# Optimization experiments

Hardware: AMD Instinct MI355X
Metric: run time of the kernel (lower is better)

Reference implementation:

```python
"""Hybrid autoregressive decoder trunk with DEPTH interleaved layers.

Even layers use a short gated convolution mixer. Odd layers use a mixture of dilated sliding-window attentions. Every token-mixing sub-layer also carries 4 memory cross-attention heads. All head groups of a layer share one combined input projection and one output projection. Each layer is followed by a ConvFFN channel mixer. Every sub-layer is sandwich RMS-normalised, and the post-norm output is added to the residual.

Inputs:
  x          (BATCH, SEQ, D_MODEL) float32   residual stream
  mem        (BATCH, 256, D_MODEL) float32   fixed memory tokens
  positions  (BATCH, SEQ) int32              token positions for rotary
  plus learned parameters (see setup_inputs).
Output: (BATCH, SEQ, D_MODEL).
"""
import jax, jax.numpy as jnp
from jax import lax

D_MODEL = 4096
BATCH = 1
SEQ = 8192
DEPTH = 2

N_MIXERS = 2
HEAD_DIM = 128
N_GROUP_HEADS = D_MODEL // 256
GROUP_WIDTH = N_GROUP_HEADS * HEAD_DIM
DILATED_GROUPS = ((128, 1), (512, 4), (2048, 16))
BLOCK = 128
CONV_WIDTH = 3 * D_MODEL // 4
SHORT_CONV = 3
MEM_TOKENS = 256
MEM_HEADS = 4
MEM_HEAD_DIM = D_MODEL // 16
MEM_WIDTH = MEM_HEADS * MEM_HEAD_DIM
D_FF = 11008
ROPE_THETA = 10000.0
EPS = 1e-6
NEG_INF = -1e30


def rmsnorm(x, g):
    xf = x.astype(jnp.float32)
    y = xf * lax.rsqrt(jnp.mean(xf * xf, axis=-1, keepdims=True) + EPS)
    return (y * g.astype(jnp.float32)).astype(x.dtype)


def causal_dwconv3(u, w):
    up = jnp.pad(u, ((0, 0), (SHORT_CONV - 1, 0), (0, 0)))
    return w[0] * up[:, :-2] + w[1] * up[:, 1:-1] + w[2] * up[:, 2:]


def rope_tables(positions):
    half = HEAD_DIM // 2
    inv_freq = ROPE_THETA ** (-jnp.arange(half, dtype=jnp.float32) * 2.0 / HEAD_DIM)
    ang = positions.astype(jnp.float32)[..., None] * inv_freq
    return jnp.cos(ang)[:, :, None, None, :], jnp.sin(ang)[:, :, None, None, :]


def apply_rope(t, cos, sin):
    tf = t.astype(jnp.float32)
    t1, t2 = jnp.split(tf, 2, axis=-1)
    return jnp.concatenate([t1 * cos - t2 * sin, t2 * cos + t1 * sin], axis=-1).astype(t.dtype)


def memory_attend(q, mem_k, mem_v):
    B, S, _ = q.shape
    qh = q.reshape(B, S, MEM_HEADS, MEM_HEAD_DIM)
    s = jnp.einsum("bshe,bmhe->bhsm", qh, mem_k, preferred_element_type=jnp.float32) * (MEM_HEAD_DIM ** -0.5)
    p = jax.nn.softmax(s, axis=-1).astype(mem_v.dtype)
    o = jnp.einsum("bhsm,bmhe->bshe", p, mem_v)
    return o.reshape(B, S, MEM_WIDTH)


def dilated_window_attention(q, k, v, dilation, steps):
    """Causal dilated sliding window attention.

    Query t attends keys t, t-d, ..., t-steps*d. Keys are gathered by stride: the sequence is split into d residue classes t = m*d + r. Each class is a causal window of `steps` over m, swept in banded blocks (own block + previous block).

    q,k,v (B,S,H,Dh). Returns o (B,S,H,Dh) and log-sum-exp (B,S,H) in float32.
    """
    B, S, H, Dh = q.shape
    L = S // dilation
    nb = -(-L // BLOCK)
    Lp = nb * BLOCK

    def blocks(t):
        t = t.reshape(B, L, dilation, H, Dh)
        t = jnp.pad(t, ((0, 0), (0, Lp - L), (0, 0), (0, 0), (0, 0)))
        return t.reshape(B, nb, BLOCK, dilation, H, Dh)

    def with_prev(t):
        prev = jnp.pad(t, ((0, 0), (1, 0), (0, 0), (0, 0), (0, 0), (0, 0)))[:, :-1]
        return jnp.concatenate([prev, t], axis=2)

    qb = blocks(q)
    kw = with_prev(blocks(k))
    vw = with_prev(blocks(v))
    s = jnp.einsum("bnqrhe,bnkrhe->bnrhqk", qb, kw, preferred_element_type=jnp.float32) * (Dh ** -0.5)
    qi = jnp.arange(BLOCK)[:, None]
    ki = jnp.arange(2 * BLOCK)[None, :]
    back = BLOCK + qi - ki
    blk = jnp.arange(nb)[:, None, None]
    valid = (back >= 0) & (back <= steps) & ((blk > 0) | (ki >= BLOCK))
    s = jnp.where(valid[None, :, None, None], s, NEG_INF)
    m = jnp.max(s, axis=-1, keepdims=True)
    p = jnp.exp(s - m)
    den = jnp.sum(p, axis=-1, keepdims=True)
    o = jnp.einsum("bnrhqk,bnkrhe->bnqrhe", (p / den).astype(v.dtype), vw)
    lse = (m + jnp.log(den))[..., 0]
    o = o.reshape(B, Lp, dilation, H, Dh)[:, :L].reshape(B, S, H, Dh)
    lse = lse.transpose(0, 1, 4, 2, 3).reshape(B, Lp, dilation, H)[:, :L].reshape(B, S, H)
    return o, lse


def short_conv_mixer(xn, w_in, conv_w, w_out, mem_k, mem_v):
    h = xn @ w_in
    b_gate = h[..., :CONV_WIDTH]
    c_gate = h[..., CONV_WIDTH:2 * CONV_WIDTH]
    u = h[..., 2 * CONV_WIDTH:3 * CONV_WIDTH]
    q_mem = h[..., 3 * CONV_WIDTH:]
    y = b_gate * causal_dwconv3(c_gate * u, conv_w)
    y_mem = memory_attend(q_mem, mem_k, mem_v)
    return jnp.concatenate([y, y_mem], axis=-1) @ w_out


def dilated_attention_mixer(xn, w_in, w_out, cos, sin, mem_k, mem_v):
    B, S, _ = xn.shape
    n_self = len(DILATED_GROUPS) * 3 * GROUP_WIDTH
    h = xn @ w_in
    qkv = h[..., :n_self].reshape(B, S, len(DILATED_GROUPS), 3, N_GROUP_HEADS, HEAD_DIM)
    q = apply_rope(qkv[:, :, :, 0], cos, sin)
    k = apply_rope(qkv[:, :, :, 1], cos, sin)
    v = qkv[:, :, :, 2]
    outs, lses = [], []
    for g, (window, dilation) in enumerate(DILATED_GROUPS):
        o, lse = dilated_window_attention(q[:, :, g], k[:, :, g], v[:, :, g], dilation, window // dilation)
        outs.append(o)
        lses.append(lse)
    alpha = jax.nn.softmax(jnp.stack(lses, axis=0), axis=0)
    merged = jnp.sum(alpha[..., None] * jnp.stack(outs, axis=0).astype(jnp.float32), axis=0)
    merged = merged.astype(xn.dtype).reshape(B, S, GROUP_WIDTH)
    y_mem = memory_attend(h[..., n_self:], mem_k, mem_v)
    return jnp.concatenate([merged, y_mem], axis=-1) @ w_out


def conv_ffn(xn, w_gate, w_up, conv_w, w_down):
    g = causal_dwconv3(xn @ w_gate, conv_w)
    return (jax.nn.silu(g) * (xn @ w_up)) @ w_down


def setup_inputs(seed: int = 0) -> dict:
    key = jax.random.key(seed)
    ks = jax.random.split(key, 20)
    f32 = jnp.float32
    n_a = (DEPTH + 1) // 2
    n_b = DEPTH // 2

    def w(k, shape, fan_in):
        return jax.random.normal(k, shape, f32) * (fan_in ** -0.5)

    def gain(k, shape):
        return 1.0 + 0.02 * jax.random.normal(k, shape, f32)

    x = jax.random.normal(ks[0], (BATCH, SEQ, D_MODEL), f32)
    mem = jax.random.normal(ks[1], (BATCH, MEM_TOKENS, D_MODEL), f32)
    offset = jax.random.randint(ks[2], (BATCH, 1), 0, 4096, dtype=jnp.int32)
    positions = offset + jnp.arange(SEQ, dtype=jnp.int32)[None, :]
    n_attn_in = len(DILATED_GROUPS) * 3 * GROUP_WIDTH + MEM_WIDTH
    return {
        "x": x,
        "mem": mem,
        "positions": positions,
        "g_mem": gain(ks[3], (D_MODEL,)),
        "w_mem_kv": w(ks[4], (D_MODEL, 2 * MEM_WIDTH), D_MODEL),
        "g_mix_pre": gain(ks[5], (DEPTH, D_MODEL)),
        "g_mix_post": gain(ks[6], (DEPTH, D_MODEL)),
        "g_ffn_pre": gain(ks[7], (DEPTH, D_MODEL)),
        "g_ffn_post": gain(ks[8], (DEPTH, D_MODEL)),
        "w_conv_in": w(ks[9], (n_a, D_MODEL, 3 * CONV_WIDTH + MEM_WIDTH), D_MODEL),
        "conv_mix_w": w(ks[10], (n_a, SHORT_CONV, CONV_WIDTH), SHORT_CONV),
        "w_conv_out": w(ks[11], (n_a, CONV_WIDTH + MEM_WIDTH, D_MODEL), CONV_WIDTH + MEM_WIDTH),
        "w_attn_in": w(ks[12], (n_b, D_MODEL, n_attn_in), D_MODEL),
        "w_attn_out": w(ks[13], (n_b, GROUP_WIDTH + MEM_WIDTH, D_MODEL), GROUP_WIDTH + MEM_WIDTH),
        "w_ffn_gate": w(ks[14], (DEPTH, D_MODEL, D_FF), D_MODEL),
        "w_ffn_up": w(ks[15], (DEPTH, D_MODEL, D_FF), D_MODEL),
        "conv_ffn_w": w(ks[16], (DEPTH, SHORT_CONV, D_FF), SHORT_CONV),
        "w_ffn_down": w(ks[17], (DEPTH, D_FF, D_MODEL), D_FF),
    }


def reference(x, mem, positions, g_mem, w_mem_kv, g_mix_pre, g_mix_post, g_ffn_pre, g_ffn_post,
              w_conv_in, conv_mix_w, w_conv_out, w_attn_in, w_attn_out,
              w_ffn_gate, w_ffn_up, conv_ffn_w, w_ffn_down):
    B = x.shape[0]
    kv = (rmsnorm(mem, g_mem) @ w_mem_kv).reshape(B, mem.shape[1], 2, MEM_HEADS, MEM_HEAD_DIM)
    mem_k, mem_v = kv[:, :, 0], kv[:, :, 1]
    cos, sin = rope_tables(positions)
    for i in range(DEPTH):
        j = i // N_MIXERS
        xn = rmsnorm(x, g_mix_pre[i])
        if i % N_MIXERS == 0:
            y = short_conv_mixer(xn, w_conv_in[j], conv_mix_w[j], w_conv_out[j], mem_k, mem_v)
        else:
            y = dilated_attention_mixer(xn, w_attn_in[j], w_attn_out[j], cos, sin, mem_k, mem_v)
        x = x + rmsnorm(y, g_mix_post[i])
        xn = rmsnorm(x, g_ffn_pre[i])
        y = conv_ffn(xn, w_ffn_gate[i], w_ffn_up[i], conv_ffn_w[i], w_ffn_down[i])
        x = x + rmsnorm(y, g_ffn_post[i])
    return x
```

## Files before the change

### kernel.hip

```cpp
#include <hip/hip_runtime.h>
#include <cstdio>
#include <cstdint>

#define LAS __attribute__((address_space(3)))
#define GAS __attribute__((address_space(1)))
typedef unsigned short bf16_t;
typedef short bf16x8 __attribute__((ext_vector_type(8)));
typedef short s16x4 __attribute__((ext_vector_type(4)));
typedef float f32x4 __attribute__((ext_vector_type(4)));
typedef unsigned u32x4 __attribute__((ext_vector_type(4)));
typedef unsigned u32x2 __attribute__((ext_vector_type(2)));

constexpr int SEQ = 8192, DM = 4096, DFF = 11008, CW = 3072, MW = 1024, GW = 2048, NMEM = 256, NHEAD = 16, HDIM = 128;
constexpr int N_CI = 3 * CW + MW;
constexpr int N_AI = 9 * GW + MW;
constexpr int N_GU = 2 * DFF;
constexpr int K_CO = CW + MW;
constexpr int K_AO = GW + MW;
constexpr float EPS = 1e-6f;

#ifndef ONE_LAUNCH
#define ONE_LAUNCH 1
#endif
constexpr int NPHASE = 19;

constexpr size_t MiB = 1u << 20;
constexpr size_t WS_CTL = 0, CTL_ZERO_BYTES = 1 * MiB;
constexpr size_t WS_WKV = 1 * MiB;
constexpr size_t WS_WCI = WS_WKV + 16 * MiB;
constexpr size_t WS_WCO = WS_WCI + 80 * MiB;
constexpr size_t WS_WAI = WS_WCO + 32 * MiB;
constexpr size_t WS_WAO = WS_WAI + 152 * MiB;
constexpr size_t WS_WGU = WS_WAO + 24 * MiB;
constexpr size_t WS_WD  = WS_WGU + 2 * 172 * MiB;
constexpr size_t WS_XN  = WS_WD + 2 * 86 * MiB;
constexpr size_t WS_R   = WS_XN + 64 * MiB;
constexpr size_t WS_S   = WS_R + 344 * MiB;
constexpr size_t WS_MEMN = WS_S + 172 * MiB;
constexpr size_t WS_KV  = WS_MEMN + 2 * MiB;
constexpr size_t WS_COS = WS_KV + 1 * MiB;
constexpr size_t WS_SIN = WS_COS + 2 * MiB;
constexpr size_t WS_LSE = WS_SIN + 2 * MiB;
constexpr size_t WS_END = WS_LSE + 2 * MiB;
constexpr int CW_BAR = 4096;

constexpr int RING_BYTES = 131072;
constexpr int LDSCTL_OFF = 146432;
constexpr int LDS_BYTES = 147456;

__device__ __forceinline__ unsigned cvt_pk_bf16(float lo, float hi) { unsigned r; asm("v_cvt_pk_bf16_f32 %0, %1, %2" : "=v"(r) : "v"(lo), "v"(hi)); return r; }
__device__ __forceinline__ float bf_lo(unsigned w) { return __uint_as_float(w << 16); }
__device__ __forceinline__ float bf_hi(unsigned w) { return __uint_as_float(w & 0xffff0000u); }
__device__ __forceinline__ int fresh_lane() { int l; asm volatile("v_mbcnt_lo_u32_b32 %0, -1, 0\n\tv_mbcnt_hi_u32_b32 %0, -1, %0" : "=v"(l)); return l; }
__device__ __forceinline__ float wave_sum(float v) {
#pragma unroll
    for (int o = 1; o < 64; o <<= 1) v += __shfl_xor(v, o);
    return v;
}

__constant__ float INV_FREQ[64] = {
1.000000000e+00f, 8.659643531e-01f, 7.498942018e-01f, 6.493816376e-01f, 5.623413324e-01f, 4.869675338e-01f, 4.216965139e-01f, 3.651741147e-01f, 3.162277639e-01f, 2.738419771e-01f, 2.371373773e-01f, 2.053525001e-01f, 1.778279394e-01f, 1.539926529e-01f, 1.333521456e-01f, 1.154781953e-01f,
1.000000015e-01f, 8.659642935e-02f, 7.498942316e-02f, 6.493816525e-02f, 5.623413250e-02f, 4.869675264e-02f, 4.216964915e-02f, 3.651741147e-02f, 3.162277490e-02f, 2.738419548e-02f, 2.371373773e-02f, 2.053525113e-02f, 1.778279431e-02f, 1.539926510e-02f, 1.333521400e-02f, 1.154781971e-02f,
9.999999776e-03f, 8.659643121e-03f, 7.498942316e-03f, 6.493816152e-03f, 5.623413250e-03f, 4.869675264e-03f, 4.216964822e-03f, 3.651741194e-03f, 3.162277630e-03f, 2.738419687e-03f, 2.371373819e-03f, 2.053525066e-03f, 1.778279431e-03f, 1.539926510e-03f, 1.333521446e-03f, 1.154782018e-03f,
1.000000047e-03f, 8.659643354e-04f, 7.498941850e-04f, 6.493816036e-04f, 5.623413017e-04f, 4.869675322e-04f, 4.216965172e-04f, 3.651741135e-04f, 3.162277571e-04f, 2.738419571e-04f, 2.371373703e-04f, 2.053525095e-04f, 1.778279402e-04f, 1.539926598e-04f, 1.333521504e-04f, 1.154782003e-04f };

namespace pg8 {
constexpr int BM = 256, BK = 64, HALF = 128, HTB = HALF * BK * 2, STAGE_BYTES = 8 * HTB, NXCD = 8, WGM = 8;
__host__ __device__ __forceinline__ int lds_byte(int r, int c) { const int st = (r >> 4) * 2 + (c >> 5), rr = r & 15, cc = c & 31, ob = rr * 64 + cc * 2; return st * 1024 + (ob ^ (((ob >> 9) & 1) << 5)); }
__host__ __device__ __forceinline__ void stage_rc(int b, int& R, int& C) { const int st = b / 1024, sb = b % 1024, swz = sb ^ (((sb >> 9) & 1) << 5); R = (st >> 1) * 16 + swz / 64; C = (st & 1) * 32 + (swz % 64) / 2; }
__host__ __device__ __forceinline__ int perm32(int rho) { const int n = rho >> 4, i = rho & 15; return 8 * (i >> 2) + 4 * n + (i & 3); }

struct Unit { int pm, pn; };
struct Gemm { const bf16_t* A; const bf16_t* Bt; int K, lda, ldb; };

struct StaticOrder {
    int nM, nN, nwg, G, c;
    __host__ __device__ void init(int M, int N, int G_, int c_) { nM = M / BM; nN = N / BM; nwg = nM * nN; G = G_; c = c_; }
    __host__ __device__ bool next(int i, Unit& u) const {
        const long L = (long)i * G + c; if (L >= nwg) return false;
        int wgid = (int)L; { const int q = nwg / NXCD, r = nwg % NXCD, xcd = wgid % NXCD, off = wgid / NXCD; wgid = (xcd < r ? xcd * (q + 1) : r * (q + 1) + (xcd - r) * q) + off; }
        const int nig = WGM * nN, gid = wgid / nig, fm = gid * WGM, gsz = (nM - fm) < WGM ? (nM - fm) : WGM;
        u.pm = fm + ((wgid % nig) % gsz); u.pn = (wgid % nig) / gsz; return true;
    }
    __device__ __forceinline__ void a_ready(const Unit&) const {}
    __device__ __forceinline__ void done(const Unit&) const {}
};

struct EpiStore {
    static constexpr bool PERM = true, AFTER_DRAIN = false;
    bf16_t* O; int ldc;
    __device__ __forceinline__ void operator()(const f32x4 (&acc)[2][2][4][2], const Unit& u, int wr, int wc, int fr, int fq) const {
        const int row0 = u.pm * BM + wr * 64 + fr, col0 = u.pn * BM + wc * 32 + 8 * fq;
#pragma unroll
        for (int ai = 0; ai < 2; ++ai)
#pragma unroll
            for (int m = 0; m < 4; ++m) { bf16_t* rowp = O + (size_t)(row0 + ai * HALF + m * 16) * ldc + col0;
#pragma unroll
                for (int bj = 0; bj < 2; ++bj) { const f32x4 v0 = acc[ai][bj][m][0], v1 = acc[ai][bj][m][1];
                    u32x4 w; w.x = cvt_pk_bf16(v0[0], v0[1]); w.y = cvt_pk_bf16(v0[2], v0[3]); w.z = cvt_pk_bf16(v1[0], v1[1]); w.w = cvt_pk_bf16(v1[2], v1[3]);
                    *(u32x4*)(rowp + bj * HALF) = w; } }
    }
};
struct EpiRope {
    static constexpr bool PERM = true, AFTER_DRAIN = false;
    bf16_t* O; int ldc; const float* cosT; const float* sinT;
    __device__ __forceinline__ void operator()(const f32x4 (&acc)[2][2][4][2], const Unit& u, int wr, int wc, int fr, int fq) const {
        const int colt = u.pn * BM;
        const bool isqk = (colt < 9 * GW) && ((colt % (3 * GW)) < 2 * GW);
        const int row0 = u.pm * BM + wr * 64 + fr;
        if (!isqk) {
            const int col0 = colt + wc * 32 + 8 * fq;
#pragma unroll
            for (int ai = 0; ai < 2; ++ai)
#pragma unroll
                for (int m = 0; m < 4; ++m) { bf16_t* rowp = O + (size_t)(row0 + ai * HALF + m * 16) * ldc + col0;
#pragma unroll
                    for (int bj = 0; bj < 2; ++bj) { const f32x4 v0 = acc[ai][bj][m][0], v1 = acc[ai][bj][m][1];
                        u32x4 w; w.x = cvt_pk_bf16(v0[0], v0[1]); w.y = cvt_pk_bf16(v0[2], v0[3]); w.z = cvt_pk_bf16(v1[0], v1[1]); w.w = cvt_pk_bf16(v1[2], v1[3]);
                        *(u32x4*)(rowp + bj * HALF) = w; } }
        } else {
            const int x0 = wc * 32 + 8 * fq, hh = x0 >> 6, d0 = x0 & 63;
#pragma unroll
            for (int ai = 0; ai < 2; ++ai)
#pragma unroll
                for (int m = 0; m < 4; ++m) { const int row = row0 + ai * HALF + m * 16;
                    const f32x4 c0 = *(const f32x4*)(cosT + (size_t)row * 64 + d0), c1 = *(const f32x4*)(cosT + (size_t)row * 64 + d0 + 4);
                    const f32x4 s0 = *(const f32x4*)(sinT + (size_t)row * 64 + d0), s1 = *(const f32x4*)(sinT + (size_t)row * 64 + d0 + 4);
                    const f32x4 a0 = acc[ai][0][m][0], a1 = acc[ai][0][m][1], b0 = acc[ai][1][m][0], b1 = acc[ai][1][m][1];
                    const f32x4 o10 = a0 * c0 - b0 * s0, o11 = a1 * c1 - b1 * s1, o20 = b0 * c0 + a0 * s0, o21 = b1 * c1 + a1 * s1;
                    bf16_t* rowp = O + (size_t)row * ldc + colt + 128 * hh + d0;
                    u32x4 w; w.x = cvt_pk_bf16(o10[0], o10[1]); w.y = cvt_pk_bf16(o10[2], o10[3]); w.z = cvt_pk_bf16(o11[0], o11[1]); w.w = cvt_pk_bf16(o11[2], o11[3]);
                    *(u32x4*)(rowp) = w;
                    w.x = cvt_pk_bf16(o20[0], o20[1]); w.y = cvt_pk_bf16(o20[2], o20[3]); w.z = cvt_pk_bf16(o21[0], o21[1]); w.w = cvt_pk_bf16(o21[2], o21[3]);
                    *(u32x4*)(rowp + 64) = w;
                    asm volatile("" ::: "memory"); }
        }
    }
};

template <class Epi, class Sched, bool ALIGN_EPI>
__device__ __forceinline__ void gemm_phase(LAS unsigned char* lds, const Gemm g, const Sched& S, const Epi& E) {
    const int tid = threadIdx.x, wid = __builtin_amdgcn_readfirstlane(tid >> 6), lane = tid & 63, wr = wid >> 2, wc = wid & 3, fr = lane & 15, fq = lane >> 4;
    const int K = g.K, nt = K / BK;
    unsigned voffA[2], voffB[2];
#pragma unroll
    for (int i = 0; i < 2; ++i) { int R, C; stage_rc(tid * 16 + i * 8192, R, C); const int Rb = Epi::PERM ? ((R & ~31) + perm32(R & 31)) : R;
        voffA[i] = (unsigned)(R * g.lda + C) * 2u; voffB[i] = (unsigned)(Rb * g.ldb + C) * 2u; }
    const size_t kstep = (size_t)(BK * 2);
    const size_t hstepA = (size_t)HALF * g.lda * 2, hstepB = (size_t)HALF * g.ldb * 2;
    const size_t tstepA = 2 * hstepA, tstepB = 2 * hstepB;
    const unsigned ldsw = (unsigned)wid * 1024u;
    const int aoff = lds_byte(wr * 64 + fr, fq * 8), boff = lds_byte(wc * 32 + fr, fq * 8);
#define PG8_SA(b, h) (((b) * 2 + (h)) * HTB)
#define PG8_SB(b, h) ((4 + (b) * 2 + (h)) * HTB)
#define PG8_STAGE(bufoff, gbase, voff) do { _Pragma("unroll") for (int _i = 0; _i < 2; ++_i) \
        __builtin_amdgcn_global_load_lds((const unsigned*)((const char*)(gbase) + (voff)[_i]), (LAS unsigned*)(lds + (bufoff) + ldsw + _i * 8192), 16, 0, 0); } while (0)
#define PG8_LDA(dst, b, h) do { _Pragma("unroll") for (int m = 0; m < 4; ++m) _Pragma("unroll") for (int k = 0; k < 2; ++k) dst[m][k] = *(const LAS bf16x8*)(lds + PG8_SA(b, h) + aoff + m * 2048 + k * 1024); } while (0)
#define PG8_LDB(dst, b, h) do { _Pragma("unroll") for (int n = 0; n < 2; ++n) _Pragma("unroll") for (int k = 0; k < 2; ++k) dst[n][k] = *(const LAS bf16x8*)(lds + PG8_SB(b, h) + boff + n * 2048 + k * 1024); } while (0)
#define PG8_MMA(ai, bj, At, Bt) do { __builtin_amdgcn_s_setprio(1); _Pragma("unroll") for (int m = 0; m < 4; ++m) _Pragma("unroll") for (int n = 0; n < 2; ++n) _Pragma("unroll") for (int k = 0; k < 2; ++k) \
        acc[ai][bj][m][n] = __builtin_amdgcn_mfma_f32_16x16x32_bf16(Bt[n][k], At[m][k], acc[ai][bj][m][n], 0, 0, 0); __builtin_amdgcn_s_setprio(0); } while (0)
#define PG8_WAIT_V(n) asm volatile("s_waitcnt vmcnt(" #n ")" ::: "memory")
#define PG8_WAIT_L(n) asm volatile("s_waitcnt lgkmcnt(" #n ")" ::: "memory")
#define PG8_BAR __builtin_amdgcn_s_barrier()
#define PG8_SCHED __builtin_amdgcn_sched_barrier(0)
    Unit cur, nxt; int ui = 0;
    if (!S.next(0, cur)) return;
    f32x4 acc[2][2][4][2];
#pragma unroll
    for (int a = 0; a < 2; ++a)
#pragma unroll
        for (int b = 0; b < 2; ++b)
#pragma unroll
            for (int m = 0; m < 4; ++m)
#pragma unroll
                for (int n = 0; n < 2; ++n) acc[a][b][m][n] = (f32x4){0.f, 0.f, 0.f, 0.f};
    bf16x8 At[4][2], B0[2][2], B1[2][2];
    const char* cA = (const char*)g.A + (size_t)cur.pm * tstepA; const char* cB = (const char*)g.Bt + (size_t)cur.pn * tstepB;
    S.a_ready(cur);
    PG8_STAGE(PG8_SB(0, 0), cB, voffB); PG8_STAGE(PG8_SB(0, 1), cB + hstepB, voffB); PG8_STAGE(PG8_SA(0, 0), cA, voffA); PG8_STAGE(PG8_SA(0, 1), cA + hstepA, voffA);
    if (wr == 1) PG8_BAR;
    PG8_WAIT_V(2); PG8_BAR;
    PG8_STAGE(PG8_SB(1, 0), cB + kstep, voffB); PG8_STAGE(PG8_SA(1, 0), cA + kstep, voffA); PG8_STAGE(PG8_SB(1, 1), cB + hstepB + kstep, voffB);
    PG8_WAIT_V(6); PG8_BAR;
    for (;;) {
        const bool has_next = S.next(ui + 1, nxt);
        const char* nA = has_next ? (const char*)g.A + (size_t)nxt.pm * tstepA : cA; const char* nB = has_next ? (const char*)g.Bt + (size_t)nxt.pn * tstepB : cB;
        for (int t = 0; t < nt; t += 2) {
            const bool last = (t == nt - 2);
            const char* a1 = cA + (size_t)(t + 1) * kstep;
            const char* a2 = last ? nA : cA + (size_t)(t + 2) * kstep; const char* b2 = last ? nB : cB + (size_t)(t + 2) * kstep;
            const char* a3 = a2 + kstep; const char* b3 = b2 + kstep;
            if (last && has_next) S.a_ready(nxt);
            PG8_LDB(B0, 0, 0); PG8_LDB(B1, 0, 1); PG8_SCHED; PG8_LDA(At, 0, 0); PG8_STAGE(PG8_SA(1, 1), a1 + hstepA, voffA);
            PG8_WAIT_V(8); PG8_WAIT_L(0); PG8_BAR; PG8_MMA(0, 0, At, B0); PG8_MMA(0, 1, At, B1); PG8_BAR; PG8_SCHED;
            PG8_LDA(At, 0, 1); PG8_STAGE(PG8_SB(0, 0), b2, voffB); PG8_STAGE(PG8_SB(0, 1), b2 + hstepB, voffB); PG8_STAGE(PG8_SA(0, 0), a2, voffA);
            PG8_WAIT_V(8); PG8_WAIT_L(0); PG8_BAR; PG8_MMA(1, 0, At, B0); PG8_MMA(1, 1, At, B1); PG8_BAR; PG8_SCHED;
            PG8_LDB(B0, 1, 0); PG8_LDB(B1, 1, 1); PG8_SCHED; PG8_LDA(At, 1, 0); PG8_STAGE(PG8_SA(0, 1), a2 + hstepA, voffA);
            PG8_WAIT_V(8); PG8_WAIT_L(0); PG8_BAR; PG8_MMA(0, 0, At, B0); PG8_MMA(0, 1, At, B1); PG8_BAR; PG8_SCHED;
            PG8_LDA(At, 1, 1); PG8_STAGE(PG8_SB(1, 0), b3, voffB); PG8_STAGE(PG8_SB(1, 1), b3 + hstepB, voffB); PG8_STAGE(PG8_SA(1, 0), a3, voffA);
            PG8_WAIT_V(8); PG8_WAIT_L(0); PG8_BAR; PG8_MMA(1, 0, At, B0); PG8_MMA(1, 1, At, B1); PG8_BAR; PG8_SCHED;
        }
        if constexpr (ALIGN_EPI) { if (wr == 0) PG8_BAR; }
        E(acc, cur, wr, wc, fr, fq); S.done(cur);
        if (!has_next) break;
#pragma unroll
        for (int a = 0; a < 2; ++a)
#pragma unroll
            for (int b = 0; b < 2; ++b)
#pragma unroll
                for (int m = 0; m < 4; ++m)
#pragma unroll
                    for (int n = 0; n < 2; ++n) acc[a][b][m][n] = (f32x4){0.f, 0.f, 0.f, 0.f};
        cur = nxt; cA = nA; cB = nB; ++ui;
        if constexpr (ALIGN_EPI) { if (wr == 1) PG8_BAR; }
    }
    PG8_WAIT_V(0);
    if constexpr (!ALIGN_EPI) { if (wr == 0) PG8_BAR; }
    PG8_BAR;
#undef PG8_SA
#undef PG8_SB
#undef PG8_STAGE
#undef PG8_LDA
#undef PG8_LDB
#undef PG8_MMA
#undef PG8_WAIT_V
#undef PG8_WAIT_L
#undef PG8_BAR
#undef PG8_SCHED
}
}

#define XB_TMO      128
#define XB_XCNT(j)  (256  + 64 * (j))
#define XB_XSUB(j)  (1280 + 64 * (j))
#define XB_XGEN(j)  (2304 + 64 * (j))
#define XB_TOP      3328
#define XB_TOPGEN   3392
#define XCD_BAR_WORDS 3456
#define XB_SPIN_CAP (1u << 18)
__device__ __forceinline__ unsigned xb_ld(unsigned* p)              { return __hip_atomic_load(p, __ATOMIC_RELAXED, __HIP_MEMORY_SCOPE_AGENT); }
__device__ __forceinline__ unsigned xb_add(unsigned* p, unsigned v) { return __hip_atomic_fetch_add(p, v, __ATOMIC_RELAXED, __HIP_MEMORY_SCOPE_AGENT); }
__device__ __forceinline__ unsigned xb_xcc_id() { return (unsigned)__builtin_amdgcn_s_getreg((3 << 11) | 20) & 0xFu; }
#define XB_SPIN(cond, bar) do { unsigned _sp = 0; while (cond) { __builtin_amdgcn_s_sleep(1); \
    if ((++_sp & 255u) == 0u) { if (xb_ld(&(bar)[XB_TMO])) break; if (_sp > XB_SPIN_CAP) { atomicAdd(&(bar)[XB_TMO], 1u); break; } } } } while (0)
struct XcdBarrier { unsigned* bar; unsigned x; volatile LAS unsigned* st; };
__device__ __forceinline__ XcdBarrier xcd_barrier_post(unsigned* bar, volatile LAS unsigned* st) {
    XcdBarrier b; b.bar = bar; b.x = xb_xcc_id(); b.st = st;
    if (threadIdx.x == 0) (void)xb_add(&bar[XB_XCNT(b.x)], 1u);
    return b;
}
__device__ __forceinline__ void xcd_barrier_complete(unsigned* bar, unsigned x, unsigned& nloc, unsigned& nx) {
    const unsigned G = gridDim.x * gridDim.y * gridDim.z;
    unsigned sum, cnt, mine, sp = 0u;
    for (;;) {
        sum = 0u; cnt = 0u; mine = 0u;
#pragma unroll
        for (unsigned j = 0; j < 16; ++j) { const unsigned c = xb_ld(&bar[XB_XCNT(j)]); sum += c; cnt += (c > 0u) ? 1u : 0u; mine = (j == x) ? c : mine; }
        if (sum == G) break;
        __builtin_amdgcn_s_sleep(1);
        if ((++sp & 255u) == 0u) { if (xb_ld(&bar[XB_TMO])) break; if (sp > XB_SPIN_CAP) { atomicAdd(&bar[XB_TMO], 1u); break; } }
    }
    nloc = mine > 0u ? mine : 1u; nx = cnt > 0u ? cnt : 1u;
}
__device__ __forceinline__ void xcd_barrier(const XcdBarrier& b) {
    asm volatile("s_waitcnt vmcnt(0)" ::: "memory");
    __syncthreads();
    if (threadIdx.x == 0) {
        unsigned* bar = b.bar;
        __builtin_amdgcn_s_waitcnt(0);
        unsigned nloc = b.st[0], nx = b.st[1];
        if (nloc == 0u) { xcd_barrier_complete(bar, b.x, nloc, nx); b.st[0] = nloc; b.st[1] = nx; }
        const unsigned old = xb_add(&bar[XB_XSUB(b.x)], 1u);
        const unsigned gen = old / nloc;
        if (old + 1u == (gen + 1u) * nloc) {
            __builtin_amdgcn_fence(__ATOMIC_RELEASE, "agent");
            asm volatile("s_waitcnt vmcnt(0)" ::: "memory");
            const unsigned og = xb_add(&bar[XB_TOP], 1u);
            const unsigned tg = og / nx;
            if (og + 1u == (tg + 1u) * nx) xb_add(&bar[XB_TOPGEN], 1u);
            else XB_SPIN(xb_ld(&bar[XB_TOPGEN]) == tg, bar);
            __builtin_amdgcn_fence(__ATOMIC_ACQUIRE, "agent");
            xb_add(&bar[XB_XGEN(b.x)], 1u);
            asm volatile("s_waitcnt vmcnt(0)" ::: "memory");
        } else {
            XB_SPIN(xb_ld(&bar[XB_XGEN(b.x)]) == gen, bar);
            __builtin_amdgcn_fence(__ATOMIC_ACQUIRE, "agent");
            asm volatile("s_waitcnt vmcnt(0)" ::: "memory");
        }
    }
    __syncthreads();
}

template <bool QKPERM>
__device__ __forceinline__ void cvt_matrix(const float* W, int K, int N, bf16_t* WT, int row_off, LAS float* scr, int gw, int ngw, int lane) {
    const int nblk = N / 32, nitems = (K / 64) * nblk;
    for (int item = gw; item < nitems; item += ngw) {
        const int kb = item / nblk, nb = item % nblk, k0 = 64 * kb, n0 = 32 * nb;
#pragma unroll 8
        for (int i = 0; i < 32; ++i) { const int kk = 2 * i + (lane >> 5); scr[kk * 33 + (lane & 31)] = W[(size_t)(k0 + kk) * N + n0 + (lane & 31)]; }
        asm volatile("s_waitcnt lgkmcnt(0)" ::: "memory");
        int d0 = n0;
        if (QKPERM) { if (n0 < 9 * GW && (n0 % (3 * GW)) < 2 * GW) d0 = (n0 & ~0xC0) | ((n0 & 0x40) << 1) | ((n0 & 0x80) >> 1); }
        const int c = lane & 7;
#pragma unroll
        for (int j = 0; j < 4; ++j) { const int n = (lane >> 3) + 8 * j; const LAS float* s = scr + (8 * c) * 33 + n;
            u32x4 o; o.x = cvt_pk_bf16(s[0 * 33], s[1 * 33]); o.y = cvt_pk_bf16(s[2 * 33], s[3 * 33]); o.z = cvt_pk_bf16(s[4 * 33], s[5 * 33]); o.w = cvt_pk_bf16(s[6 * 33], s[7 * 33]);
            *(u32x4*)(WT + (size_t)(row_off + d0 + n) * K + k0 + 8 * c) = o; }
        asm volatile("s_waitcnt lgkmcnt(0)" ::: "memory");
    }
}
__device__ __forceinline__ void rms_row_to_bf16(const float* xrow, const float* g, bf16_t* orow, int) {
    const int lane = fresh_lane();
    const f32x4* xr = (const f32x4*)xrow + lane;
    f32x4 v[16]; float s = 0.f;
#pragma unroll
    for (int j = 0; j < 16; ++j) { v[j] = xr[64 * j]; s += (v[j].x * v[j].x + v[j].y * v[j].y) + (v[j].z * v[j].z + v[j].w * v[j].w); }
    const float rstd = 1.0f / sqrtf(wave_sum(s) * (1.f / DM) + EPS);
    const f32x4* gr = (const f32x4*)g + lane; u32x2* o8 = (u32x2*)orow + lane;
#pragma unroll
    for (int j = 0; j < 16; ++j) { const f32x4 gv = gr[64 * j]; u32x2 w; w.x = cvt_pk_bf16(v[j].x * rstd * gv.x, v[j].y * rstd * gv.y); w.y = cvt_pk_bf16(v[j].z * rstd * gv.z, v[j].w * rstd * gv.w); o8[64 * j] = w; }
}
__device__ __forceinline__ void norm_res_row(const float* xsrc, const bf16_t* yrow, const float* gpost, const float* gpre, float* xout, bf16_t* xn, int) {
    const int lane = fresh_lane();
    const u32x2* yr = (const u32x2*)yrow + lane; f32x4 y[16]; float s = 0.f;
#pragma unroll
    for (int j = 0; j < 16; ++j) { const u32x2 w = yr[64 * j]; y[j] = (f32x4){bf_lo(w.x), bf_hi(w.x), bf_lo(w.y), bf_hi(w.y)}; s += (y[j].x * y[j].x + y[j].y * y[j].y) + (y[j].z * y[j].z + y[j].w * y[j].w); }
    const float rstd = 1.0f / sqrtf(wave_sum(s) * (1.f / DM) + EPS);
    const f32x4* xr = (const f32x4*)xsrc + lane; const f32x4* gp = (const f32x4*)gpost + lane; f32x4* xo = (f32x4*)xout + lane; float s2 = 0.f;
#pragma unroll
    for (int j = 0; j < 16; ++j) { const f32x4 xv = xr[64 * j], gv = gp[64 * j]; y[j] = xv + y[j] * rstd * gv; xo[64 * j] = y[j]; s2 += (y[j].x * y[j].x + y[j].y * y[j].y) + (y[j].z * y[j].z + y[j].w * y[j].w); }
    if (xn) {
        const float rstd2 = 1.0f / sqrtf(wave_sum(s2) * (1.f / DM) + EPS);
        const f32x4* gr = (const f32x4*)gpre + lane; u32x2* o8 = (u32x2*)xn + lane;
#pragma unroll
        for (int j = 0; j < 16; ++j) { const f32x4 gv = gr[64 * j]; u32x2 w; w.x = cvt_pk_bf16(y[j].x * rstd2 * gv.x, y[j].y * rstd2 * gv.y); w.y = cvt_pk_bf16(y[j].z * rstd2 * gv.z, y[j].w * rstd2 * gv.w); o8[64 * j] = w; }
    }
}
__device__ __forceinline__ void unpack8(const u32x4 w, float (&f)[8]) { f[0] = bf_lo(w.x); f[1] = bf_hi(w.x); f[2] = bf_lo(w.y); f[3] = bf_hi(w.y); f[4] = bf_lo(w.z); f[5] = bf_hi(w.z); f[6] = bf_lo(w.w); f[7] = bf_hi(w.w); }
__device__ __forceinline__ u32x4 pack8f(const float (&f)[8]) { u32x4 w; w.x = cvt_pk_bf16(f[0], f[1]); w.y = cvt_pk_bf16(f[2], f[3]); w.z = cvt_pk_bf16(f[4], f[5]); w.w = cvt_pk_bf16(f[6], f[7]); return w; }

__device__ __forceinline__ void conv_gate_phase(const bf16_t* H, const float* cw  , bf16_t* A2  , int gtid, int nthreads) {
    constexpr int RB = 32, NCG = CW / 8, NIT = (SEQ / RB) * NCG;
    for (int it = gtid; it < NIT; it += nthreads) {
        const int cg = it % NCG, rb = it / NCG, c0 = cg * 8, t0 = rb * RB;
        float w0[8], w1[8], w2[8], m2[8], m1[8];
#pragma unroll
        for (int i = 0; i < 8; ++i) { w0[i] = cw[c0 + i]; w1[i] = cw[CW + c0 + i]; w2[i] = cw[2 * CW + c0 + i]; m2[i] = 0.f; m1[i] = 0.f; }
        if (t0 >= 2) {
            float a[8], b[8];
            unpack8(*(const u32x4*)(H + (size_t)(t0 - 2) * N_CI + CW + c0), a); unpack8(*(const u32x4*)(H + (size_t)(t0 - 2) * N_CI + 2 * CW + c0), b);
#pragma unroll
            for (int i = 0; i < 8; ++i) m2[i] = a[i] * b[i];
            unpack8(*(const u32x4*)(H + (size_t)(t0 - 1) * N_CI + CW + c0), a); unpack8(*(const u32x4*)(H + (size_t)(t0 - 1) * N_CI + 2 * CW + c0), b);
#pragma unroll
            for (int i = 0; i < 8; ++i) m1[i] = a[i] * b[i];
        }
#pragma unroll 4
        for (int r = 0; r < RB; ++r) {
            const bf16_t* hr = H + (size_t)(t0 + r) * N_CI + c0;
            float bg[8], cgt[8], uu[8], o[8];
            unpack8(*(const u32x4*)(hr), bg); unpack8(*(const u32x4*)(hr + CW), cgt); unpack8(*(const u32x4*)(hr + 2 * CW), uu);
#pragma unroll
            for (int i = 0; i < 8; ++i) { const float cu = cgt[i] * uu[i]; o[i] = bg[i] * (w0[i] * m2[i] + w1[i] * m1[i] + w2[i] * cu); m2[i] = m1[i]; m1[i] = cu; }
            *(u32x4*)(A2 + (size_t)(t0 + r) * K_CO + c0) = pack8f(o);
        }
    }
}
__device__ __forceinline__ void ffn_act_phase(const bf16_t* GU, const float* cw  , bf16_t* ACT  , int gtid, int nthreads) {
    constexpr int RB = 32, NCG = DFF / 8, NIT = (SEQ / RB) * NCG;
    for (int it = gtid; it < NIT; it += nthreads) {
        const int cg = it % NCG, rb = it / NCG, c0 = cg * 8, t0 = rb * RB;
        float w0[8], w1[8], w2[8], m2[8], m1[8];
#pragma unroll
        for (int i = 0; i < 8; ++i) { w0[i] = cw[c0 + i]; w1[i] = cw[DFF + c0 + i]; w2[i] = cw[2 * DFF + c0 + i]; m2[i] = 0.f; m1[i] = 0.f; }
        if (t0 >= 2) { unpack8(*(const u32x4*)(GU + (size_t)(t0 - 2) * N_GU + c0), m2); unpack8(*(const u32x4*)(GU + (size_t)(t0 - 1) * N_GU + c0), m1); }
#pragma unroll 4
        for (int r = 0; r < RB; ++r) {
            const bf16_t* hr = GU + (size_t)(t0 + r) * N_GU + c0;
            float gg[8], uu[8], o[8];
            unpack8(*(const u32x4*)(hr), gg); unpack8(*(const u32x4*)(hr + DFF), uu);
#pragma unroll
            for (int i = 0; i < 8; ++i) { const float gc = w0[i] * m2[i] + w1[i] * m1[i] + w2[i] * gg[i]; const float sg = gc / (1.0f + __expf(-gc)); o[i] = sg * uu[i]; m2[i] = m1[i]; m1[i] = gg[i]; }
            *(u32x4*)(ACT + (size_t)(t0 + r) * DFF + c0) = pack8f(o);
        }
    }
}
__device__ __forceinline__ void merge_phase(const bf16_t* OG  , const float* LSE  , bf16_t* A2  , int gtid, int nthreads) {
    constexpr int NIT = SEQ * (GW / 8);
    for (int it = gtid; it < NIT; it += nthreads) {
        const int ch = it % (GW / 8), t = it / (GW / 8), hd = ch >> 4;
        const float l0 = LSE[(size_t)(0 * 16 + hd) * SEQ + t];
        const float l1 = LSE[(size_t)(1 * 16 + hd) * SEQ + (t & 3) * (SEQ / 4) + (t >> 2)];
        const float l2 = LSE[(size_t)(2 * 16 + hd) * SEQ + (t & 15) * (SEQ / 16) + (t >> 4)];
        const float mx = fmaxf(l0, fmaxf(l1, l2));
        const float e0 = __expf(l0 - mx), e1 = __expf(l1 - mx), e2 = __expf(l2 - mx), inv = 1.0f / (e0 + e1 + e2);
        float a[8], b[8], c[8], o[8];
        unpack8(*(const u32x4*)(OG + (size_t)t * GW + ch * 8), a); unpack8(*(const u32x4*)(OG + (size_t)(SEQ + t) * GW + ch * 8), b); unpack8(*(const u32x4*)(OG + (size_t)(2 * SEQ + t) * GW + ch * 8), c);
#pragma unroll
        for (int i = 0; i < 8; ++i) o[i] = (e0 * a[i] + e1 * b[i] + e2 * c[i]) * inv;
        *(u32x4*)(A2 + (size_t)t * K_AO + ch * 8) = pack8f(o);
    }
}

template <int HD, int STR>
__device__ __forceinline__ void attn_load_tile(LAS unsigned char* dst, const bf16_t* src, long stride, int valid_from, int tid) {
    constexpr int CPR = HD / 8, PER = 256 * CPR / 512;
    u32x4 v[PER];
#pragma unroll
    for (int j = 0; j < PER; ++j) { const int idx = tid + 512 * j, row = idx / CPR, ch = idx % CPR;
        v[j] = (u32x4){0u, 0u, 0u, 0u}; if (row >= valid_from) v[j] = *(const u32x4*)(src + (long)row * stride + ch * 8); }
#pragma unroll
    for (int j = 0; j < PER; ++j) { const int idx = tid + 512 * j, row = idx / CPR, ch = idx % CPR; *(LAS u32x4*)(dst + row * STR + ch * 16) = v[j]; }
}
template <int HD, int NT, bool DIL>
__device__ __forceinline__ void attn_unit(LAS unsigned char* lds, const bf16_t* Qp, long qstride, const bf16_t* Kp, const bf16_t* Vp, long kvstride, int valid_from,
                                          bf16_t* Op, long ostride, float* lsep, float scale) {
    constexpr int KSTR = HD * 2 + 16, VSTR = HD * 2 + 32, NC = (NT + 1) / 2, NDT = HD / 16, NQC = HD / 32;
    constexpr bool BOTH = (256 * KSTR + 256 * VSTR) <= LDSCTL_OFF;
    const int tid = threadIdx.x, w = __builtin_amdgcn_readfirstlane(tid >> 6), lane = tid & 63, lq = lane & 15, g4 = lane >> 4;
    LAS unsigned char* Kl = lds; LAS unsigned char* Vl = BOTH ? lds + 256 * KSTR : lds;
    __syncthreads();
    attn_load_tile<HD, KSTR>(Kl, Kp, kvstride, valid_from, tid);
    if (BOTH) attn_load_tile<HD, VSTR>(Vl, Vp, kvstride, valid_from, tid);
    bf16x8 qf[NQC];
#pragma unroll
    for (int c = 0; c < NQC; ++c) qf[c] = *(const bf16x8*)(Qp + (long)(16 * w + lq) * qstride + 32 * c + 8 * g4);
    __syncthreads();
    const int jt0 = DIL ? w : 0;
    f32x4 s[NT];
#pragma unroll
    for (int j = 0; j < NT; ++j) { s[j] = (f32x4){0.f, 0.f, 0.f, 0.f}; const LAS unsigned char* kr = Kl + (16 * (jt0 + j) + lq) * KSTR + 16 * g4;
#pragma unroll
        for (int c = 0; c < NQC; ++c) { const bf16x8 kf = *(const LAS bf16x8*)(kr + 64 * c); s[j] = __builtin_amdgcn_mfma_f32_16x16x32_bf16(kf, qf[c], s[j], 0, 0, 0); } }
    if (!BOTH) { __syncthreads(); attn_load_tile<HD, VSTR>(Vl, Vp, kvstride, valid_from, tid); }
    const float NEG = -__builtin_inff();
    float mx = NEG;
    const int qi = 16 * w + lq;
#pragma unroll
    for (int j = 0; j < NT; ++j)
#pragma unroll
        for (int e = 0; e < 4; ++e) { if (DIL) { const int kr = 16 * (jt0 + j) + 4 * g4 + e; const bool ok = (kr >= qi) && (kr <= qi + 128) && (kr >= valid_from); s[j][e] = ok ? s[j][e] : NEG; } mx = fmaxf(mx, s[j][e]); }
    mx = fmaxf(mx, __shfl_xor(mx, 16)); mx = fmaxf(mx, __shfl_xor(mx, 32));
    const float c2 = scale * 1.4426950408889634f, mb = -mx * c2; float sum = 0.f;
#pragma unroll
    for (int j = 0; j < NT; ++j)
#pragma unroll
        for (int e = 0; e < 4; ++e) { const float p = __builtin_amdgcn_exp2f(fmaf(s[j][e], c2, mb)); s[j][e] = p; sum += p; }
    sum += __shfl_xor(sum, 16); sum += __shfl_xor(sum, 32);
    const float inv = 1.0f / sum;
    bf16x8 pf[NC];
#pragma unroll
    for (int cc = 0; cc < NC; ++cc) { u32x4 wv; wv.x = cvt_pk_bf16(s[2 * cc][0], s[2 * cc][1]); wv.y = cvt_pk_bf16(s[2 * cc][2], s[2 * cc][3]);
        if (2 * cc + 1 < NT) { wv.z = cvt_pk_bf16(s[(2 * cc + 1) % NT][0], s[(2 * cc + 1) % NT][1]); wv.w = cvt_pk_bf16(s[(2 * cc + 1) % NT][2], s[(2 * cc + 1) % NT][3]); } else { wv.z = 0u; wv.w = 0u; }
        pf[cc] = __builtin_bit_cast(bf16x8, wv); }
    if (!BOTH) __syncthreads();
    f32x4 o[NDT];
#pragma unroll
    for (int dt = 0; dt < NDT; ++dt) o[dt] = (f32x4){0.f, 0.f, 0.f, 0.f};
    const unsigned vbase = (unsigned)(size_t)Vl + (unsigned)((16 * jt0 + 4 * g4 + (lq >> 2)) * VSTR + (lq & 3) * 8);
#pragma unroll
    for (int cc = 0; cc < NC; ++cc) {
        const unsigned va = vbase + (unsigned)(cc * 32 * VSTR);
        constexpr int T1OFF = 16 * VSTR;
        const bool has1 = (2 * cc + 1 < NT);
#pragma unroll
        for (int d4 = 0; d4 < NDT; d4 += 4) {
            s16x4 a0, a1, a2, a3, b0, b1, b2, b3;
#define TRRD(dst, addr, off) asm volatile("ds_read_b64_tr_b16 %0, %1 offset:%2" : "=&v"(dst) : "v"(addr), "i"(off) : "memory")
            if (has1) {
                TRRD(a0, va, (d4 + 0) * 32); TRRD(b0, va, (d4 + 0) * 32 + T1OFF); TRRD(a1, va, (d4 + 1) * 32); TRRD(b1, va, (d4 + 1) * 32 + T1OFF);
                TRRD(a2, va, (d4 + 2) * 32); TRRD(b2, va, (d4 + 2) * 32 + T1OFF); TRRD(a3, va, (d4 + 3) * 32); TRRD(b3, va, (d4 + 3) * 32 + T1OFF);
            } else {
                TRRD(a0, va, (d4 + 0) * 32); TRRD(b0, va, (d4 + 0) * 32); TRRD(a1, va, (d4 + 1) * 32); TRRD(b1, va, (d4 + 1) * 32);
                TRRD(a2, va, (d4 + 2) * 32); TRRD(b2, va, (d4 + 2) * 32); TRRD(a3, va, (d4 + 3) * 32); TRRD(b3, va, (d4 + 3) * 32);
            }
#undef TRRD
            asm volatile("s_waitcnt lgkmcnt(0)" ::: "memory"); __builtin_amdgcn_sched_barrier(0);
            o[d4 + 0] = __builtin_amdgcn_mfma_f32_16x16x32_bf16((bf16x8){a0[0], a0[1], a0[2], a0[3], b0[0], b0[1], b0[2], b0[3]}, pf[cc], o[d4 + 0], 0, 0, 0);
            o[d4 + 1] = __builtin_amdgcn_mfma_f32_16x16x32_bf16((bf16x8){a1[0], a1[1], a1[2], a1[3], b1[0], b1[1], b1[2], b1[3]}, pf[cc], o[d4 + 1], 0, 0, 0);
            o[d4 + 2] = __builtin_amdgcn_mfma_f32_16x16x32_bf16((bf16x8){a2[0], a2[1], a2[2], a2[3], b2[0], b2[1], b2[2], b2[3]}, pf[cc], o[d4 + 2], 0, 0, 0);
            o[d4 + 3] = __builtin_amdgcn_mfma_f32_16x16x32_bf16((bf16x8){a3[0], a3[1], a3[2], a3[3], b3[0], b3[1], b3[2], b3[3]}, pf[cc], o[d4 + 3], 0, 0, 0);
        }
    }
    bf16_t* orow = Op + (long)qi * ostride + 4 * g4;
#pragma unroll
    for (int dt = 0; dt < NDT; ++dt) { u32x2 wv; wv.x = cvt_pk_bf16(o[dt][0] * inv, o[dt][1] * inv); wv.y = cvt_pk_bf16(o[dt][2] * inv, o[dt][3] * inv); *(u32x2*)(orow + 16 * dt) = wv; }
    if (lsep && g4 == 0) lsep[qi] = mx * scale + __logf(sum);
}

struct Args {
    const float* x; const float* mem; const int* pos; const float* g_mem; const float* w_mem_kv; const float* g_mix_pre; const float* g_mix_post; const float* g_ffn_pre; const float* g_ffn_post;
    const float* w_conv_in; const float* conv_mix_w; const float* w_conv_out; const float* w_attn_in; const float* w_attn_out; const float* w_ffn_gate; const float* w_ffn_up; const float* conv_ffn_w; const float* w_ffn_down;
    float* out; unsigned char* ws; int ph_lo, ph_hi;
};

__global__ void __launch_bounds__(512, 2) fwd_kernel(Args a) {
    extern __shared__ __attribute__((aligned(16))) unsigned char lds_raw[];
    LAS unsigned char* lds = (LAS unsigned char*)lds_raw;
    volatile LAS unsigned* MISC = (volatile LAS unsigned*)(lds + LDSCTL_OFF);
    const int tid = threadIdx.x, lane = tid & 63, wave = __builtin_amdgcn_readfirstlane(tid >> 6);
    const int G = gridDim.x, bx = blockIdx.x;
    const int gtid = bx * 512 + tid, nthreads = G * 512, gw = bx * 8 + wave, ngw = G * 8;
    unsigned char* ws = a.ws;
    unsigned* ctl = (unsigned*)(ws + WS_CTL);
    bf16_t* WKV = (bf16_t*)(ws + WS_WKV); bf16_t* WCI = (bf16_t*)(ws + WS_WCI); bf16_t* WCO = (bf16_t*)(ws + WS_WCO); bf16_t* WAI = (bf16_t*)(ws + WS_WAI); bf16_t* WAO = (bf16_t*)(ws + WS_WAO);
    bf16_t* WGU = (bf16_t*)(ws + WS_WGU); bf16_t* WD = (bf16_t*)(ws + WS_WD);
    bf16_t* XN = (bf16_t*)(ws + WS_XN); bf16_t* H = (bf16_t*)(ws + WS_R); bf16_t* GU = (bf16_t*)(ws + WS_R); bf16_t* Y = (bf16_t*)(ws + WS_R);
    bf16_t* ACT = (bf16_t*)(ws + WS_S); bf16_t* A2 = (bf16_t*)(ws + WS_S); bf16_t* OG = (bf16_t*)(ws + WS_S + 64 * MiB);
    bf16_t* MEMN = (bf16_t*)(ws + WS_MEMN); bf16_t* KV = (bf16_t*)(ws + WS_KV); float* COS = (float*)(ws + WS_COS); float* SIN = (float*)(ws + WS_SIN); float* LSE = (float*)(ws + WS_LSE);

    for (int u = tid; u < (LDS_BYTES - LDSCTL_OFF) / 4; u += 512) ((LAS unsigned*)(lds + LDSCTL_OFF))[u] = 0u;
    __syncthreads();
    XcdBarrier bar; bar.bar = ctl + CW_BAR; bar.x = 0; bar.st = nullptr;
    if (ONE_LAUNCH) bar = xcd_barrier_post(ctl + CW_BAR, MISC + 8);
    const int lo = a.ph_lo, hi = a.ph_hi;
#define IN(k) (lo <= (k) && (k) < hi)
#define SEAM(k) do { if (IN(k) && IN((k) + 1)) xcd_barrier(bar); } while (0)
    constexpr size_t SZ_GU = (size_t)N_GU * DM, SZ_D = (size_t)DM * DFF;

    if (IN(0)) {
        LAS float* scr = (LAS float*)(lds + wave * 16384);
        cvt_matrix<false>(a.w_mem_kv, DM, 2 * MW, WKV, 0, scr, gw, ngw, lane);
        for (int m = gw; m < NMEM; m += ngw) rms_row_to_bf16(a.mem + (size_t)m * DM, a.g_mem, MEMN + (size_t)m * DM, lane);
        for (int m = gw; m < SEQ; m += ngw) rms_row_to_bf16(a.x + (size_t)m * DM, a.g_mix_pre, XN + (size_t)m * DM, lane);
        for (int idx = gtid; idx < SEQ * 64; idx += nthreads) { const int t = idx >> 6, i = idx & 63;
            const float ang = (float)a.pos[t] * INV_FREQ[i];
            const double kq = rint((double)ang * 0.15915494309189535); double r = fma(-kq, 6.283185307179586, (double)ang); r = fma(-kq, 2.4492935982947064e-16, r);
            const float rf = (float)r; COS[idx] = cosf(rf); SIN[idx] = sinf(rf); }
    }
    SEAM(0);
    if (IN(1)) {
        if (bx < 8) {
            pg8::Gemm g{MEMN, WKV, DM, DM, DM}; pg8::StaticOrder S; S.init(NMEM, 2 * MW, 8, bx);
            pg8::EpiStore E{KV, 2 * MW};
            pg8::gemm_phase<pg8::EpiStore, pg8::StaticOrder, true>(lds, g, S, E);
        } else {
            LAS float* scr = (LAS float*)(lds + wave * 16384);
            const int cw_ = (bx - 8) * 8 + wave, ncw = (G - 8) * 8;
            cvt_matrix<false>(a.w_conv_in, DM, N_CI, WCI, 0, scr, cw_, ncw, lane);
            cvt_matrix<false>(a.w_conv_out, K_CO, DM, WCO, 0, scr, cw_, ncw, lane);
            cvt_matrix<false>(a.w_ffn_gate, DM, DFF, WGU, 0, scr, cw_, ncw, lane);
            cvt_matrix<false>(a.w_ffn_up, DM, DFF, WGU, DFF, scr, cw_, ncw, lane);
            cvt_matrix<false>(a.w_ffn_down, DFF, DM, WD, 0, scr, cw_, ncw, lane);
            cvt_matrix<true>(a.w_attn_in, DM, N_AI, WAI, 0, scr, cw_, ncw, lane);
            cvt_matrix<false>(a.w_attn_out, K_AO, DM, WAO, 0, scr, cw_, ncw, lane);
            cvt_matrix<false>(a.w_ffn_gate + SZ_D, DM, DFF, WGU + SZ_GU, 0, scr, cw_, ncw, lane);
            cvt_matrix<false>(a.w_ffn_up + SZ_D, DM, DFF, WGU + SZ_GU, DFF, scr, cw_, ncw, lane);
            cvt_matrix<false>(a.w_ffn_down + SZ_D, DFF, DM, WD + SZ_D, 0, scr, cw_, ncw, lane);
        }
    }
    SEAM(1);
    if (IN(2)) {
        pg8::Gemm g{XN, WCI, DM, DM, DM}; pg8::StaticOrder S; S.init(SEQ, N_CI, G, bx);
        pg8::EpiStore E{H, N_CI};
        pg8::gemm_phase<pg8::EpiStore, pg8::StaticOrder, true>(lds, g, S, E);
    }
    SEAM(2);
    if (IN(3)) {
        for (int u = bx; u < 4 * (SEQ / 128); u += G) { const int hd = u / (SEQ / 128), qb = u % (SEQ / 128);
            attn_unit<256, 16, false>(lds, H + (size_t)(128 * qb) * N_CI + 3 * CW + 256 * hd, N_CI, KV + 256 * hd, KV + MW + 256 * hd, 2 * MW, 0,
                                      A2 + (size_t)(128 * qb) * K_CO + CW + 256 * hd, K_CO, nullptr, 0.0625f); }
        conv_gate_phase(H, a.conv_mix_w, A2, gtid, nthreads);
    }
    SEAM(3);
    if (IN(4)) {
        pg8::Gemm g{A2, WCO, K_CO, K_CO, K_CO}; pg8::StaticOrder S; S.init(SEQ, DM, G, bx);
        pg8::EpiStore E{Y, DM};
        pg8::gemm_phase<pg8::EpiStore, pg8::StaticOrder, true>(lds, g, S, E);
    }
    SEAM(4);
    if (IN(5)) { for (int m = gw; m < SEQ; m += ngw) norm_res_row(a.x + (size_t)m * DM, Y + (size_t)m * DM, a.g_mix_post, a.g_ffn_pre, a.out + (size_t)m * DM, XN + (size_t)m * DM, lane); }
    SEAM(5);
    if (IN(6)) {
        pg8::Gemm g{XN, WGU, DM, DM, DM}; pg8::StaticOrder S; S.init(SEQ, N_GU, G, bx);
        pg8::EpiStore E{GU, N_GU};
        pg8::gemm_phase<pg8::EpiStore, pg8::StaticOrder, true>(lds, g, S, E);
    }
    SEAM(6);
    if (IN(7)) ffn_act_phase(GU, a.conv_ffn_w, ACT, gtid, nthreads);
    SEAM(7);
    if (IN(8)) {
        pg8::Gemm g{ACT, WD, DFF, DFF, DFF}; pg8::StaticOrder S; S.init(SEQ, DM, G, bx);
        pg8::EpiStore E{Y, DM};
        pg8::gemm_phase<pg8::EpiStore, pg8::StaticOrder, true>(lds, g, S, E);
    }
    SEAM(8);
    if (IN(9)) { for (int m = gw; m < SEQ; m += ngw) norm_res_row(a.out + (size_t)m * DM, Y + (size_t)m * DM, a.g_ffn_post, a.g_mix_pre + DM, a.out + (size_t)m * DM, XN + (size_t)m * DM, lane); }
    SEAM(9);
    if (IN(10)) {
        pg8::Gemm g{XN, WAI, DM, DM, DM}; pg8::StaticOrder S; S.init(SEQ, N_AI, G, bx);
        pg8::EpiRope E{H, N_AI, COS, SIN};
        pg8::gemm_phase<pg8::EpiRope, pg8::StaticOrder, true>(lds, g, S, E);
    }
    SEAM(10);
    if (IN(11)) {
        for (int u = bx; u < 3 * 16 * 64; u += G) {
            const int grp = u >> 10, rem = u & 1023, hd = rem >> 6, blk = rem & 63;
            const int dsh = 2 * grp, d = 1 << dsh, nbr = 64 >> dsh, r = blk / nbr, nb = blk % nbr;
            const long ts = (long)d * N_AI;
            const bf16_t* base = H + (size_t)r * N_AI + grp * (3 * GW) + hd * HDIM;
            const long p0 = 128L * nb;
            attn_unit<128, 9, true>(lds, base + p0 * ts, ts, base + GW + (p0 - 128) * ts, base + 2 * GW + (p0 - 128) * ts, ts, nb == 0 ? 128 : 0,
                                    OG + ((size_t)grp * SEQ + r) * GW + hd * HDIM + p0 * (long)d * GW, (long)d * GW,
                                    LSE + (size_t)(grp * 16 + hd) * SEQ + (size_t)r * (SEQ >> dsh) + p0, 0.08838834764831845f);
        }
        for (int u = bx; u < 4 * (SEQ / 128); u += G) { const int hd = u / (SEQ / 128), qb = u % (SEQ / 128);
            attn_unit<256, 16, false>(lds, H + (size_t)(128 * qb) * N_AI + 9 * GW + 256 * hd, N_AI, KV + 256 * hd, KV + MW + 256 * hd, 2 * MW, 0,
                                      A2 + (size_t)(128 * qb) * K_AO + GW + 256 * hd, K_AO, nullptr, 0.0625f); }
    }
    SEAM(11);
    if (IN(12)) merge_phase(OG, LSE, A2, gtid, nthreads);
    SEAM(12);
    if (IN(13)) {
        pg8::Gemm g{A2, WAO, K_AO, K_AO, K_AO}; pg8::StaticOrder S; S.init(SEQ, DM, G, bx);
        pg8::EpiStore E{Y, DM};
        pg8::gemm_phase<pg8::EpiStore, pg8::StaticOrder, true>(lds, g, S, E);
    }
    SEAM(13);
    if (IN(14)) { for (int m = gw; m < SEQ; m += ngw) norm_res_row(a.out + (size_t)m * DM, Y + (size_t)m * DM, a.g_mix_post + DM, a.g_ffn_pre + DM, a.out + (size_t)m * DM, XN + (size_t)m * DM, lane); }
    SEAM(14);
    if (IN(15)) {
        pg8::Gemm g{XN, WGU + SZ_GU, DM, DM, DM}; pg8::StaticOrder S; S.init(SEQ, N_GU, G, bx);
        pg8::EpiStore E{GU, N_GU};
        pg8::gemm_phase<pg8::EpiStore, pg8::StaticOrder, true>(lds, g, S, E);
    }
    SEAM(15);
    if (IN(16)) ffn_act_phase(GU, a.conv_ffn_w + 3 * DFF, ACT, gtid, nthreads);
    SEAM(16);
    if (IN(17)) {
        pg8::Gemm g{ACT, WD + SZ_D, DFF, DFF, DFF}; pg8::StaticOrder S; S.init(SEQ, DM, G, bx);
        pg8::EpiStore E{Y, DM};
        pg8::gemm_phase<pg8::EpiStore, pg8::StaticOrder, true>(lds, g, S, E);
    }
    SEAM(17);
    if (IN(18)) { for (int m = gw; m < SEQ; m += ngw) norm_res_row(a.out + (size_t)m * DM, Y + (size_t)m * DM, a.g_ffn_post + DM, nullptr, a.out + (size_t)m * DM, nullptr, lane); }
#undef IN
#undef SEAM
}

extern "C" void kernel_launch(void* const* d_in, const int* in_sizes, int n_in, void* d_out, int out_size, void* d_ws, size_t ws_size, hipStream_t stream) {
    static int grid = 0;
    if (grid == 0) {
        if (n_in != 18 || in_sizes[0] != SEQ * DM || out_size != SEQ * DM || ws_size < WS_END) { fprintf(stderr, "kernel_launch: unexpected shapes (n_in %d, in0 %d, out %d, ws %zu < %zu?)\n", n_in, n_in > 0 ? in_sizes[0] : -1, out_size, ws_size, (size_t)WS_END); grid = -1; return; }
        int dev = 0, cus = 0;
        if (hipGetDevice(&dev) != hipSuccess || hipDeviceGetAttribute(&cus, hipDeviceAttributeMultiprocessorCount, dev) != hipSuccess) { grid = -1; return; }
        if (hipFuncSetAttribute((const void*)fwd_kernel, hipFuncAttributeMaxDynamicSharedMemorySize, LDS_BYTES) != hipSuccess) { fprintf(stderr, "kernel_launch: hipFuncSetAttribute failed\n"); grid = -1; return; }
        int per_cu = 0;
        if (hipOccupancyMaxActiveBlocksPerMultiprocessor(&per_cu, (const void*)fwd_kernel, 512, LDS_BYTES) != hipSuccess || per_cu < 1) fprintf(stderr, "kernel_launch: occupancy query says %d\n", per_cu);
        (void)hipGetLastError();
        grid = cus;
        if (grid < 16) { fprintf(stderr, "kernel_launch: needs >= 16 CUs\n"); grid = -1; return; }
    }
    if (grid < 0) return;
    (void)hipMemsetAsync((char*)d_ws + WS_CTL, 0, CTL_ZERO_BYTES, stream);
    Args a{};
    a.x = (const float*)d_in[0]; a.mem = (const float*)d_in[1]; a.pos = (const int*)d_in[2]; a.g_mem = (const float*)d_in[3]; a.w_mem_kv = (const float*)d_in[4];
    a.g_mix_pre = (const float*)d_in[5]; a.g_mix_post = (const float*)d_in[6]; a.g_ffn_pre = (const float*)d_in[7]; a.g_ffn_post = (const float*)d_in[8];
    a.w_conv_in = (const float*)d_in[9]; a.conv_mix_w = (const float*)d_in[10]; a.w_conv_out = (const float*)d_in[11]; a.w_attn_in = (const float*)d_in[12]; a.w_attn_out = (const float*)d_in[13];
    a.w_ffn_gate = (const float*)d_in[14]; a.w_ffn_up = (const float*)d_in[15]; a.conv_ffn_w = (const float*)d_in[16]; a.w_ffn_down = (const float*)d_in[17];
    a.out = (float*)d_out; a.ws = (unsigned char*)d_ws;
#if ONE_LAUNCH
    a.ph_lo = 0; a.ph_hi = NPHASE;
    hipLaunchKernelGGL(fwd_kernel, dim3(grid), dim3(512), LDS_BYTES, stream, a);
#else
    for (int p = 0; p < NPHASE; ++p) { a.ph_lo = p; a.ph_hi = p + 1; hipLaunchKernelGGL(fwd_kernel, dim3(grid), dim3(512), LDS_BYTES, stream, a); }
#endif
}
```

Measured before the change: 6.907 ms.

## Fuse FFN causal conv and SiLU gating into gate/up GEMM epilogue

Interleaves the gate and up weight columns so each 256-wide GEMM tile holds matching gate and up channels. The epilogue then applies the causal depthwise conv (using DPP lane rotations and an LDS halo exchange between waves), SiLU and the up multiply, writing ACT directly instead of a bf16 GU buffer. The first two rows of each 256-row tile depend on the previous tile, so their raw values and halo values go to fp32 scratch and a small fix-up phase recomputes them. This removes the full GU write and reread plus the separate activation pass, at the cost of a heavier epilogue, an extra barrier, and added probe code that is off by default.

New measurement: 6.759 ms. 2.1% less time.

```diff
diff --git a/kernel.hip b/kernel.hip
--- a/kernel.hip
+++ b/kernel.hip
@@ -41,7 +41,10 @@
 constexpr size_t WS_COS = WS_KV + 1 * MiB;
 constexpr size_t WS_SIN = WS_COS + 2 * MiB;
 constexpr size_t WS_LSE = WS_SIN + 2 * MiB;
-constexpr size_t WS_END = WS_LSE + 2 * MiB;
+constexpr size_t WS_HALOG = WS_LSE + 2 * MiB;
+constexpr size_t WS_FIRSTG = WS_HALOG + 3 * MiB;
+constexpr size_t WS_FIRSTU = WS_FIRSTG + 3 * MiB;
+constexpr size_t WS_END = WS_FIRSTU + 3 * MiB;
 constexpr int CW_BAR = 4096;
 
 constexpr int RING_BYTES = 131072;
@@ -52,6 +55,7 @@
 __device__ __forceinline__ float bf_lo(unsigned w) { return __uint_as_float(w << 16); }
 __device__ __forceinline__ float bf_hi(unsigned w) { return __uint_as_float(w & 0xffff0000u); }
 __device__ __forceinline__ int fresh_lane() { int l; asm volatile("v_mbcnt_lo_u32_b32 %0, -1, 0\n\tv_mbcnt_hi_u32_b32 %0, -1, %0" : "=v"(l)); return l; }
+__device__ __forceinline__ int fresh_tid() { int t = threadIdx.x; asm volatile("" : "+v"(t)); return t; }
 __device__ __forceinline__ float wave_sum(float v) {
 #pragma unroll
     for (int o = 1; o < 64; o <<= 1) v += __shfl_xor(v, o);
@@ -71,6 +75,10 @@
 __host__ __device__ __forceinline__ int perm32(int rho) { const int n = rho >> 4, i = rho & 15; return 8 * (i >> 2) + 4 * n + (i & 3); }
 
 struct Unit { int pm, pn; };
+struct SameTileOrder { int n;
+    __device__ bool next(int i, Unit& u) const { if (i >= n) return false; u.pm = 0; u.pn = 0; return true; }
+    __device__ __forceinline__ void a_ready(const Unit&) const {}
+    __device__ __forceinline__ void done(const Unit&) const {} };
 struct Gemm { const bf16_t* A; const bf16_t* Bt; int K, lda, ldb; };
 
 struct StaticOrder {
@@ -138,9 +146,72 @@
     }
 };
 
+
+__device__ __forceinline__ float dpp_ror1(float v) { return __builtin_bit_cast(float, __builtin_amdgcn_update_dpp(0, __builtin_bit_cast(int, v), 0x121, 0xf, 0xf, false)); }
+__device__ __forceinline__ float dpp_ror2(float v) { return __builtin_bit_cast(float, __builtin_amdgcn_update_dpp(0, __builtin_bit_cast(int, v), 0x122, 0xf, 0xf, false)); }
+struct EpiFfn {
+    static constexpr bool PERM = true, AFTER_DRAIN = false;
+    bf16_t* ACT; const float* cw; float* HALOG; float* FIRSTG; float* FIRSTU; LAS unsigned char* xl;
+    __device__ __forceinline__ void operator()(const f32x4 (&acc)[2][2][4][2], const Unit& u, int wr, int wc, int fr, int fq) const {
+        const int ch0 = u.pn * 128 + wc * 32 + 8 * fq;
+        LAS f32x4* hl = (LAS f32x4*)xl;
+        if (fr >= 14) {
+#pragma unroll
+            for (int ai = 0; ai < 2; ++ai) { const int idx = ((((ai * 2 + wr) * 4 + wc) * 2 + (fr - 14)) * 4 + fq) * 2; hl[idx] = acc[ai][0][3][0]; hl[idx + 1] = acc[ai][0][3][1]; }
+        }
+        float w0[8], w1[8], w2[8];
+        { const f32x4 a0 = *(const f32x4*)(cw + ch0), a1 = *(const f32x4*)(cw + ch0 + 4), b0 = *(const f32x4*)(cw + DFF + ch0), b1 = *(const f32x4*)(cw + DFF + ch0 + 4), c0 = *(const f32x4*)(cw + 2 * DFF + ch0), c1 = *(const f32x4*)(cw + 2 * DFF + ch0 + 4);
+#pragma unroll
+          for (int i = 0; i < 4; ++i) { w0[i] = a0[i]; w0[4 + i] = a1[i]; w1[i] = b0[i]; w1[4 + i] = b1[i]; w2[i] = c0[i]; w2[4 + i] = c1[i]; } }
+        asm volatile("s_waitcnt lgkmcnt(0)" ::: "memory"); __builtin_amdgcn_s_barrier(); asm volatile("" ::: "memory");
+#pragma unroll
+        for (int ai = 0; ai < 2; ++ai) {
+            const bool ext = (wr == 0 && ai == 0);
+            float x14[8], x15[8];
+            if (ext) {
+#pragma unroll
+                for (int i = 0; i < 8; ++i) { x14[i] = 0.f; x15[i] = 0.f; }
+            } else {
+                const int sai = (wr == 1) ? ai : 0, swr = (wr == 1) ? 0 : 1;
+                const int b = ((((sai * 2 + swr) * 4 + wc) * 2) * 4 + fq) * 2;
+                const f32x4 p0 = hl[b], p1 = hl[b + 1], q0 = hl[b + 8], q1 = hl[b + 9];
+#pragma unroll
+                for (int i = 0; i < 4; ++i) { x14[i] = p0[i]; x14[4 + i] = p1[i]; x15[i] = q0[i]; x15[4 + i] = q1[i]; }
+            }
+            float r1p[8], r2p[8];
+#pragma unroll
+            for (int i = 0; i < 8; ++i) { r1p[i] = x15[i]; r2p[i] = (fr == 0) ? x14[i] : x15[i]; }
+#pragma unroll
+            for (int m = 0; m < 4; ++m) {
+                float cur[8], up[8], o[8];
+#pragma unroll
+                for (int i = 0; i < 4; ++i) { cur[i] = acc[ai][0][m][0][i]; cur[4 + i] = acc[ai][0][m][1][i]; up[i] = acc[ai][1][m][0][i]; up[4 + i] = acc[ai][1][m][1][i]; }
+                const int row = u.pm * BM + ai * HALF + wr * 64 + m * 16 + fr;
+#pragma unroll
+                for (int i = 0; i < 8; ++i) {
+                    const float r1 = dpp_ror1(cur[i]), r2 = dpp_ror2(cur[i]);
+                    const float p1 = (fr >= 1) ? r1 : r1p[i], p2 = (fr >= 2) ? r2 : r2p[i];
+                    const float g = w0[i] * p2 + w1[i] * p1 + w2[i] * cur[i];
+                    o[i] = g / (1.0f + __expf(-g)) * up[i];
+                    r1p[i] = r1; r2p[i] = r2;
+                }
+                const bool first2 = ext && m == 0 && fr < 2 && u.pm > 0;
+                if (!first2) {
+                    u32x4 w; w.x = cvt_pk_bf16(o[0], o[1]); w.y = cvt_pk_bf16(o[2], o[3]); w.z = cvt_pk_bf16(o[4], o[5]); w.w = cvt_pk_bf16(o[6], o[7]);
+                    *(u32x4*)(ACT + (size_t)row * DFF + ch0) = w;
+                } else {
+                    float* fg = FIRSTG + (size_t)(u.pm * 2 + fr) * DFF + ch0; float* fu = FIRSTU + (size_t)(u.pm * 2 + fr) * DFF + ch0;
+                    *(f32x4*)fg = acc[ai][0][m][0]; *(f32x4*)(fg + 4) = acc[ai][0][m][1]; *(f32x4*)fu = acc[ai][1][m][0]; *(f32x4*)(fu + 4) = acc[ai][1][m][1];
+                }
+                if (ai == 1 && wr == 1 && m == 3 && fr >= 14) { float* hg = HALOG + (size_t)(u.pm * 2 + fr - 14) * DFF + ch0; *(f32x4*)hg = acc[ai][0][m][0]; *(f32x4*)(hg + 4) = acc[ai][0][m][1]; }
+            }
+        }
+    }
+};
+
 template <class Epi, class Sched, bool ALIGN_EPI>
 __device__ __forceinline__ void gemm_phase(LAS unsigned char* lds, const Gemm g, const Sched& S, const Epi& E) {
-    const int tid = threadIdx.x, wid = __builtin_amdgcn_readfirstlane(tid >> 6), lane = tid & 63, wr = wid >> 2, wc = wid & 3, fr = lane & 15, fq = lane >> 4;
+    const int tid = fresh_tid(), wid = __builtin_amdgcn_readfirstlane(tid >> 6), lane = tid & 63, wr = wid >> 2, wc = wid & 3, fr = lane & 15, fq = lane >> 4;
     const int K = g.K, nt = K / BK;
     unsigned voffA[2], voffB[2];
 #pragma unroll
@@ -291,8 +362,9 @@
     __syncthreads();
 }
 
-template <bool QKPERM>
-__device__ __forceinline__ void cvt_matrix(const float* W, int K, int N, bf16_t* WT, int row_off, LAS float* scr, int gw, int ngw, int lane) {
+template <int MODE  >
+__device__ __forceinline__ void cvt_matrix(const float* W, int K, int N, bf16_t* WT, int row_off, LAS float* scr, int gw, int ngw, int) {
+    const int lane = fresh_lane();
     const int nblk = N / 32, nitems = (K / 64) * nblk;
     for (int item = gw; item < nitems; item += ngw) {
         const int kb = item / nblk, nb = item % nblk, k0 = 64 * kb, n0 = 32 * nb;
@@ -300,7 +372,9 @@
         for (int i = 0; i < 32; ++i) { const int kk = 2 * i + (lane >> 5); scr[kk * 33 + (lane & 31)] = W[(size_t)(k0 + kk) * N + n0 + (lane & 31)]; }
         asm volatile("s_waitcnt lgkmcnt(0)" ::: "memory");
         int d0 = n0;
-        if (QKPERM) { if (n0 < 9 * GW && (n0 % (3 * GW)) < 2 * GW) d0 = (n0 & ~0xC0) | ((n0 & 0x40) << 1) | ((n0 & 0x80) >> 1); }
+        if (MODE == 1) { if (n0 < 9 * GW && (n0 % (3 * GW)) < 2 * GW) d0 = (n0 & ~0xC0) | ((n0 & 0x40) << 1) | ((n0 & 0x80) >> 1); }
+        if (MODE == 2) d0 = (n0 >> 7) * 256 + (n0 & 127);
+        if (MODE == 3) d0 = (n0 >> 7) * 256 + 128 + (n0 & 127);
         const int c = lane & 7;
 #pragma unroll
         for (int j = 0; j < 4; ++j) { const int n = (lane >> 3) + 8 * j; const LAS float* s = scr + (8 * c) * 33 + n;
@@ -341,6 +415,7 @@
 
 __device__ __forceinline__ void conv_gate_phase(const bf16_t* H, const float* cw  , bf16_t* A2  , int gtid, int nthreads) {
     constexpr int RB = 32, NCG = CW / 8, NIT = (SEQ / RB) * NCG;
+    asm volatile("" : "+v"(gtid));
     for (int it = gtid; it < NIT; it += nthreads) {
         const int cg = it % NCG, rb = it / NCG, c0 = cg * 8, t0 = rb * RB;
         float w0[8], w1[8], w2[8], m2[8], m1[8];
@@ -366,27 +441,26 @@
         }
     }
 }
-__device__ __forceinline__ void ffn_act_phase(const bf16_t* GU, const float* cw  , bf16_t* ACT  , int gtid, int nthreads) {
-    constexpr int RB = 32, NCG = DFF / 8, NIT = (SEQ / RB) * NCG;
+__device__ __forceinline__ void ffn_fix_phase(const float* HALOG, const float* FIRSTG, const float* FIRSTU, const float* cw, bf16_t* ACT, int gtid, int nthreads) {
+    constexpr int NC4 = DFF / 4, NIT = 31 * NC4;
+    asm volatile("" : "+v"(gtid));
     for (int it = gtid; it < NIT; it += nthreads) {
-        const int cg = it % NCG, rb = it / NCG, c0 = cg * 8, t0 = rb * RB;
-        float w0[8], w1[8], w2[8], m2[8], m1[8];
-#pragma unroll
-        for (int i = 0; i < 8; ++i) { w0[i] = cw[c0 + i]; w1[i] = cw[DFF + c0 + i]; w2[i] = cw[2 * DFF + c0 + i]; m2[i] = 0.f; m1[i] = 0.f; }
-        if (t0 >= 2) { unpack8(*(const u32x4*)(GU + (size_t)(t0 - 2) * N_GU + c0), m2); unpack8(*(const u32x4*)(GU + (size_t)(t0 - 1) * N_GU + c0), m1); }
-#pragma unroll 4
-        for (int r = 0; r < RB; ++r) {
-            const bf16_t* hr = GU + (size_t)(t0 + r) * N_GU + c0;
-            float gg[8], uu[8], o[8];
-            unpack8(*(const u32x4*)(hr), gg); unpack8(*(const u32x4*)(hr + DFF), uu);
-#pragma unroll
-            for (int i = 0; i < 8; ++i) { const float gc = w0[i] * m2[i] + w1[i] * m1[i] + w2[i] * gg[i]; const float sg = gc / (1.0f + __expf(-gc)); o[i] = sg * uu[i]; m2[i] = m1[i]; m1[i] = gg[i]; }
-            *(u32x4*)(ACT + (size_t)(t0 + r) * DFF + c0) = pack8f(o);
-        }
+        const int pm = 1 + it / NC4, c = (it % NC4) * 4;
+        const f32x4 gm2 = *(const f32x4*)(HALOG + (size_t)((pm - 1) * 2 + 0) * DFF + c), gm1 = *(const f32x4*)(HALOG + (size_t)((pm - 1) * 2 + 1) * DFF + c);
+        const f32x4 g0 = *(const f32x4*)(FIRSTG + (size_t)(pm * 2 + 0) * DFF + c), g1 = *(const f32x4*)(FIRSTG + (size_t)(pm * 2 + 1) * DFF + c);
+        const f32x4 u0 = *(const f32x4*)(FIRSTU + (size_t)(pm * 2 + 0) * DFF + c), u1 = *(const f32x4*)(FIRSTU + (size_t)(pm * 2 + 1) * DFF + c);
+        const f32x4 w0 = *(const f32x4*)(cw + c), w1 = *(const f32x4*)(cw + DFF + c), w2 = *(const f32x4*)(cw + 2 * DFF + c);
+        float o0[4], o1[4];
+#pragma unroll
+        for (int i = 0; i < 4; ++i) { const float a = w0[i] * gm2[i] + w1[i] * gm1[i] + w2[i] * g0[i], b = w0[i] * gm1[i] + w1[i] * g0[i] + w2[i] * g1[i];
+            o0[i] = a / (1.0f + __expf(-a)) * u0[i]; o1[i] = b / (1.0f + __expf(-b)) * u1[i]; }
+        u32x2 w; w.x = cvt_pk_bf16(o0[0], o0[1]); w.y = cvt_pk_bf16(o0[2], o0[3]); *(u32x2*)(ACT + (size_t)(256 * pm) * DFF + c) = w;
+        w.x = cvt_pk_bf16(o1[0], o1[1]); w.y = cvt_pk_bf16(o1[2], o1[3]); *(u32x2*)(ACT + (size_t)(256 * pm + 1) * DFF + c) = w;
     }
 }
 __device__ __forceinline__ void merge_phase(const bf16_t* OG  , const float* LSE  , bf16_t* A2  , int gtid, int nthreads) {
     constexpr int NIT = SEQ * (GW / 8);
+    asm volatile("" : "+v"(gtid));
     for (int it = gtid; it < NIT; it += nthreads) {
         const int ch = it % (GW / 8), t = it / (GW / 8), hd = ch >> 4;
         const float l0 = LSE[(size_t)(0 * 16 + hd) * SEQ + t];
@@ -417,7 +491,7 @@
                                           bf16_t* Op, long ostride, float* lsep, float scale) {
     constexpr int KSTR = HD * 2 + 16, VSTR = HD * 2 + 32, NC = (NT + 1) / 2, NDT = HD / 16, NQC = HD / 32;
     constexpr bool BOTH = (256 * KSTR + 256 * VSTR) <= LDSCTL_OFF;
-    const int tid = threadIdx.x, w = __builtin_amdgcn_readfirstlane(tid >> 6), lane = tid & 63, lq = lane & 15, g4 = lane >> 4;
+    const int tid = fresh_tid(), w = __builtin_amdgcn_readfirstlane(tid >> 6), lane = tid & 63, lq = lane & 15, g4 = lane >> 4;
     LAS unsigned char* Kl = lds; LAS unsigned char* Vl = BOTH ? lds + 256 * KSTR : lds;
     __syncthreads();
     attn_load_tile<HD, KSTR>(Kl, Kp, kvstride, valid_from, tid);
@@ -508,6 +582,7 @@
     bf16_t* XN = (bf16_t*)(ws + WS_XN); bf16_t* H = (bf16_t*)(ws + WS_R); bf16_t* GU = (bf16_t*)(ws + WS_R); bf16_t* Y = (bf16_t*)(ws + WS_R);
     bf16_t* ACT = (bf16_t*)(ws + WS_S); bf16_t* A2 = (bf16_t*)(ws + WS_S); bf16_t* OG = (bf16_t*)(ws + WS_S + 64 * MiB);
     bf16_t* MEMN = (bf16_t*)(ws + WS_MEMN); bf16_t* KV = (bf16_t*)(ws + WS_KV); float* COS = (float*)(ws + WS_COS); float* SIN = (float*)(ws + WS_SIN); float* LSE = (float*)(ws + WS_LSE);
+    float* HALOG = (float*)(ws + WS_HALOG); float* FIRSTG = (float*)(ws + WS_FIRSTG); float* FIRSTU = (float*)(ws + WS_FIRSTU);
 
     for (int u = tid; u < (LDS_BYTES - LDSCTL_OFF) / 4; u += 512) ((LAS unsigned*)(lds + LDSCTL_OFF))[u] = 0u;
     __syncthreads();
@@ -520,7 +595,7 @@
 
     if (IN(0)) {
         LAS float* scr = (LAS float*)(lds + wave * 16384);
-        cvt_matrix<false>(a.w_mem_kv, DM, 2 * MW, WKV, 0, scr, gw, ngw, lane);
+        cvt_matrix<0>(a.w_mem_kv, DM, 2 * MW, WKV, 0, scr, gw, ngw, lane);
         for (int m = gw; m < NMEM; m += ngw) rms_row_to_bf16(a.mem + (size_t)m * DM, a.g_mem, MEMN + (size_t)m * DM, lane);
         for (int m = gw; m < SEQ; m += ngw) rms_row_to_bf16(a.x + (size_t)m * DM, a.g_mix_pre, XN + (size_t)m * DM, lane);
         for (int idx = gtid; idx < SEQ * 64; idx += nthreads) { const int t = idx >> 6, i = idx & 63;
@@ -537,16 +612,16 @@
         } else {
             LAS float* scr = (LAS float*)(lds + wave * 16384);
             const int cw_ = (bx - 8) * 8 + wave, ncw = (G - 8) * 8;
-            cvt_matrix<false>(a.w_conv_in, DM, N_CI, WCI, 0, scr, cw_, ncw, lane);
-            cvt_matrix<false>(a.w_conv_out, K_CO, DM, WCO, 0, scr, cw_, ncw, lane);
-            cvt_matrix<false>(a.w_ffn_gate, DM, DFF, WGU, 0, scr, cw_, ncw, lane);
-            cvt_matrix<false>(a.w_ffn_up, DM, DFF, WGU, DFF, scr, cw_, ncw, lane);
-            cvt_matrix<false>(a.w_ffn_down, DFF, DM, WD, 0, scr, cw_, ncw, lane);
-            cvt_matrix<true>(a.w_attn_in, DM, N_AI, WAI, 0, scr, cw_, ncw, lane);
-            cvt_matrix<false>(a.w_attn_out, K_AO, DM, WAO, 0, scr, cw_, ncw, lane);
-            cvt_matrix<false>(a.w_ffn_gate + SZ_D, DM, DFF, WGU + SZ_GU, 0, scr, cw_, ncw, lane);
-            cvt_matrix<false>(a.w_ffn_up + SZ_D, DM, DFF, WGU + SZ_GU, DFF, scr, cw_, ncw, lane);
-            cvt_matrix<false>(a.w_ffn_down + SZ_D, DFF, DM, WD + SZ_D, 0, scr, cw_, ncw, lane);
+            cvt_matrix<0>(a.w_conv_in, DM, N_CI, WCI, 0, scr, cw_, ncw, lane);
+            cvt_matrix<0>(a.w_conv_out, K_CO, DM, WCO, 0, scr, cw_, ncw, lane);
+            cvt_matrix<2>(a.w_ffn_gate, DM, DFF, WGU, 0, scr, cw_, ncw, lane);
+            cvt_matrix<3>(a.w_ffn_up, DM, DFF, WGU, 0, scr, cw_, ncw, lane);
+            cvt_matrix<0>(a.w_ffn_down, DFF, DM, WD, 0, scr, cw_, ncw, lane);
+            cvt_matrix<1>(a.w_attn_in, DM, N_AI, WAI, 0, scr, cw_, ncw, lane);
+            cvt_matrix<0>(a.w_attn_out, K_AO, DM, WAO, 0, scr, cw_, ncw, lane);
+            cvt_matrix<2>(a.w_ffn_gate + SZ_D, DM, DFF, WGU + SZ_GU, 0, scr, cw_, ncw, lane);
+            cvt_matrix<3>(a.w_ffn_up + SZ_D, DM, DFF, WGU + SZ_GU, 0, scr, cw_, ncw, lane);
+            cvt_matrix<0>(a.w_ffn_down + SZ_D, DFF, DM, WD + SZ_D, 0, scr, cw_, ncw, lane);
         }
     }
     SEAM(1);
@@ -573,11 +648,11 @@
     SEAM(5);
     if (IN(6)) {
         pg8::Gemm g{XN, WGU, DM, DM, DM}; pg8::StaticOrder S; S.init(SEQ, N_GU, G, bx);
-        pg8::EpiStore E{GU, N_GU};
-        pg8::gemm_phase<pg8::EpiStore, pg8::StaticOrder, true>(lds, g, S, E);
+        pg8::EpiFfn E{ACT, a.conv_ffn_w, HALOG, FIRSTG, FIRSTU, lds + RING_BYTES};
+        pg8::gemm_phase<pg8::EpiFfn, pg8::StaticOrder, true>(lds, g, S, E);
     }
     SEAM(6);
-    if (IN(7)) ffn_act_phase(GU, a.conv_ffn_w, ACT, gtid, nthreads);
+    if (IN(7)) ffn_fix_phase(HALOG, FIRSTG, FIRSTU, a.conv_ffn_w, ACT, gtid, nthreads);
     SEAM(7);
     if (IN(8)) {
         pg8::Gemm g{ACT, WD, DFF, DFF, DFF}; pg8::StaticOrder S; S.init(SEQ, DM, G, bx);
@@ -621,11 +696,11 @@
     SEAM(14);
     if (IN(15)) {
         pg8::Gemm g{XN, WGU + SZ_GU, DM, DM, DM}; pg8::StaticOrder S; S.init(SEQ, N_GU, G, bx);
-        pg8::EpiStore E{GU, N_GU};
-        pg8::gemm_phase<pg8::EpiStore, pg8::StaticOrder, true>(lds, g, S, E);
+        pg8::EpiFfn E{ACT, a.conv_ffn_w + 3 * DFF, HALOG, FIRSTG, FIRSTU, lds + RING_BYTES};
+        pg8::gemm_phase<pg8::EpiFfn, pg8::StaticOrder, true>(lds, g, S, E);
     }
     SEAM(15);
-    if (IN(16)) ffn_act_phase(GU, a.conv_ffn_w + 3 * DFF, ACT, gtid, nthreads);
+    if (IN(16)) ffn_fix_phase(HALOG, FIRSTG, FIRSTU, a.conv_ffn_w + 3 * DFF, ACT, gtid, nthreads);
     SEAM(16);
     if (IN(17)) {
         pg8::Gemm g{ACT, WD + SZ_D, DFF, DFF, DFF}; pg8::StaticOrder S; S.init(SEQ, DM, G, bx);
@@ -634,6 +709,59 @@
     }
     SEAM(17);
     if (IN(18)) { for (int m = gw; m < SEQ; m += ngw) norm_res_row(a.out + (size_t)m * DM, Y + (size_t)m * DM, a.g_ffn_post + DM, nullptr, a.out + (size_t)m * DM, nullptr, lane); }
+
+#ifdef PROBE
+    xcd_barrier(bar);
+#if PROBE == 1
+    { LAS float* scr = (LAS float*)(lds + wave * 16384);
+      if (bx >= 8) { const int cw_ = (bx - 8) * 8 + wave, ncw = (G - 8) * 8;
+            cvt_matrix<0>(a.w_conv_in, DM, N_CI, WCI, 0, scr, cw_, ncw, lane);
+            cvt_matrix<0>(a.w_conv_out, K_CO, DM, WCO, 0, scr, cw_, ncw, lane);
+            cvt_matrix<2>(a.w_ffn_gate, DM, DFF, WGU, 0, scr, cw_, ncw, lane);
+            cvt_matrix<3>(a.w_ffn_up, DM, DFF, WGU, 0, scr, cw_, ncw, lane);
+            cvt_matrix<0>(a.w_ffn_down, DFF, DM, WD, 0, scr, cw_, ncw, lane);
+            cvt_matrix<1>(a.w_attn_in, DM, N_AI, WAI, 0, scr, cw_, ncw, lane);
+            cvt_matrix<0>(a.w_attn_out, K_AO, DM, WAO, 0, scr, cw_, ncw, lane);
+            cvt_matrix<2>(a.w_ffn_gate + SZ_D, DM, DFF, WGU + SZ_GU, 0, scr, cw_, ncw, lane);
+            cvt_matrix<3>(a.w_ffn_up + SZ_D, DM, DFF, WGU + SZ_GU, 0, scr, cw_, ncw, lane);
+            cvt_matrix<0>(a.w_ffn_down + SZ_D, DFF, DM, WD + SZ_D, 0, scr, cw_, ncw, lane); } }
+#elif PROBE == 8
+    { pg8::Gemm g{ACT, WD, DFF, DFF, DFF}; pg8::StaticOrder S; S.init(SEQ, DM, G, bx);
+      pg8::EpiStore E{Y, DM};
+      pg8::gemm_phase<pg8::EpiStore, pg8::StaticOrder, true>(lds, g, S, E); }
+#elif PROBE == 4
+    { pg8::Gemm g{A2, WCO, K_CO, K_CO, K_CO}; pg8::StaticOrder S; S.init(SEQ, DM, G, bx);
+      pg8::EpiStore E{Y, DM};
+      pg8::gemm_phase<pg8::EpiStore, pg8::StaticOrder, true>(lds, g, S, E); }
+#elif PROBE == 40
+    { pg8::Gemm g{A2, WCO, K_CO, K_CO, K_CO}; pg8::SameTileOrder S; S.n = 2;
+      pg8::EpiStore E{Y, DM};
+      pg8::gemm_phase<pg8::EpiStore, pg8::SameTileOrder, true>(lds, g, S, E); }
+#elif PROBE == 6
+    { pg8::Gemm g{XN, WGU, DM, DM, DM}; pg8::StaticOrder S; S.init(SEQ, N_GU, G, bx);
+      pg8::EpiFfn E{ACT, a.conv_ffn_w, HALOG, FIRSTG, FIRSTU, lds + RING_BYTES};
+      pg8::gemm_phase<pg8::EpiFfn, pg8::StaticOrder, true>(lds, g, S, E); }
+#elif PROBE == 5
+    { float* scratch_x = (float*)(ws + WS_S);
+      for (int m = gw; m < SEQ; m += ngw) norm_res_row(a.x + (size_t)m * DM, Y + (size_t)m * DM, a.g_mix_post, a.g_ffn_pre, scratch_x + (size_t)m * DM, XN + (size_t)m * DM, lane); }
+#elif PROBE == 3
+    { for (int u = bx; u < 4 * (SEQ / 128); u += G) { const int hd = u / (SEQ / 128), qb = u % (SEQ / 128);
+            attn_unit<256, 16, false>(lds, H + (size_t)(128 * qb) * N_CI + 3 * CW + 256 * hd, N_CI, KV + 256 * hd, KV + MW + 256 * hd, 2 * MW, 0,
+                                      A2 + (size_t)(128 * qb) * K_CO + CW + 256 * hd, K_CO, nullptr, 0.0625f); }
+        conv_gate_phase(H, a.conv_mix_w, A2, gtid, nthreads); }
+#elif PROBE == 11
+    { for (int u = bx; u < 3 * 16 * 64; u += G) {
+            const int grp = u >> 10, rem = u & 1023, hd = rem >> 6, blk = rem & 63;
+            const int dsh = 2 * grp, d = 1 << dsh, nbr = 64 >> dsh, r = blk / nbr, nb = blk % nbr;
+            const long ts = (long)d * N_AI;
+            const bf16_t* base = H + (size_t)r * N_AI + grp * (3 * GW) + hd * HDIM;
+            const long p0 = 128L * nb;
+            attn_unit<128, 9, true>(lds, base + p0 * ts, ts, base + GW + (p0 - 128) * ts, base + 2 * GW + (p0 - 128) * ts, ts, nb == 0 ? 128 : 0,
+                                    OG + ((size_t)grp * SEQ + r) * GW + hd * HDIM + p0 * (long)d * GW, (long)d * GW,
+                                    LSE + (size_t)(grp * 16 + hd) * SEQ + (size_t)r * (SEQ >> dsh) + p0, 0.08838834764831845f);
+        } }
+#endif
+#endif
 #undef IN
 #undef SEAM
 }
```
